# Optimization experiments

Measured on AMD Instinct MI355X. Metric: run time of the kernel, lower is better.

## Reference

```python
"""Hybrid decoder block: parallel head groups (Hymba-style) of FoX forgetting attention and xLSTM mLSTM,
then a SwiGLU FFN, then a Gemma-3n-style gated per-layer input embedding.

Inputs:  x (BATCH, SEQ, D_MODEL) float32, p (DEPTH, BATCH, SEQ, PLE_DIM) float32, per-layer weights stacked on a leading DEPTH axis.
Output:  (BATCH, SEQ, D_MODEL).
"""
import jax, jax.numpy as jnp
from jax import lax
import numpy as np

D_MODEL = 2048
BATCH = 4
SEQ = 4096
DEPTH = 1

PLE_DIM = 256
ATTN_HEADS = 8
ATTN_HEAD_DIM = 128
ATTN_BLOCK = 128
MLSTM_HEADS = 4
MLSTM_QK_DIM = 128
MLSTM_V_DIM = 256
MLSTM_CHUNK = 64
CONV_WIDTH = 4
ATTN_WIDTH = ATTN_HEADS * ATTN_HEAD_DIM
MLSTM_QK_WIDTH = MLSTM_HEADS * MLSTM_QK_DIM
MLSTM_WIDTH = MLSTM_HEADS * MLSTM_V_DIM
MIX_WIDTH = ATTN_WIDTH + MLSTM_WIDTH
D_FF = -(-8 * D_MODEL // (3 * 256)) * 256
IN_WIDTHS = (ATTN_WIDTH, ATTN_WIDTH, ATTN_WIDTH, ATTN_HEADS,
             MLSTM_QK_WIDTH, MLSTM_QK_WIDTH, MLSTM_WIDTH, MLSTM_HEADS, MLSTM_HEADS, MLSTM_WIDTH)
IN_COLS = sum(IN_WIDTHS)
EPS = 1e-6


def rms_norm(u, w):
    uf = u.astype(jnp.float32)
    y = uf * lax.rsqrt(jnp.mean(uf * uf, axis=-1, keepdims=True) + EPS)
    return y.astype(u.dtype) * w


def causal_dwconv(u, w, b):
    K, C = w.shape
    out = lax.conv_general_dilated(u, w[:, None, :], window_strides=(1,), padding=[(K - 1, 0)],
                                   dimension_numbers=('NWC', 'WIO', 'NWC'), feature_group_count=C)
    return out + b


def forgetting_attention(q, k, v, logf):
    B, S, H, d = q.shape
    q = q.transpose(0, 2, 1, 3)
    k = k.transpose(0, 2, 1, 3)
    v = v.transpose(0, 2, 1, 3)
    c = jnp.cumsum(logf, axis=1).transpose(0, 2, 1)
    kpos = jnp.arange(S)
    scale = d ** -0.5

    def block(bi):
        start = bi * ATTN_BLOCK
        qb = lax.dynamic_slice_in_dim(q, start, ATTN_BLOCK, axis=2)
        cb = lax.dynamic_slice_in_dim(c, start, ATTN_BLOCK, axis=2)
        s = jnp.einsum('bhqd,bhkd->bhqk', qb, k).astype(jnp.float32) * scale
        s = s + cb[..., :, None] - c[..., None, :]
        qpos = start + jnp.arange(ATTN_BLOCK)
        s = jnp.where(kpos[None, :] <= qpos[:, None], s, -jnp.inf)
        pr = jax.nn.softmax(s, axis=-1).astype(v.dtype)
        return jnp.einsum('bhqk,bhkd->bhqd', pr, v)

    o = lax.map(block, jnp.arange(S // ATTN_BLOCK))
    return o.transpose(1, 0, 3, 2, 4).reshape(B, S, H * d)


def mlstm_chunkwise(q, k, v, i_pre, logf):
    B, H, S, dk = q.shape
    dv = v.shape[-1]
    L = MLSTM_CHUNK
    NC = S // L
    qc = jnp.moveaxis(q.reshape(B, H, NC, L, dk), 2, 0)
    kc = jnp.moveaxis(k.reshape(B, H, NC, L, dk), 2, 0)
    vc = jnp.moveaxis(v.reshape(B, H, NC, L, dv), 2, 0)
    ic = jnp.moveaxis(i_pre.reshape(B, H, NC, L), 2, 0)
    fc = jnp.moveaxis(logf.reshape(B, H, NC, L), 2, 0)
    causal = jnp.tril(jnp.ones((L, L), dtype=bool))

    def step(carry, xs):
        C, n, m = carry
        qt, kt, vt, it, ft = xs
        b = jnp.cumsum(ft, axis=-1)
        D = b[..., :, None] - b[..., None, :] + it[..., None, :]
        D = jnp.where(causal, D, -jnp.inf)
        inter = b + m[..., None]
        m_t = jnp.maximum(inter, jnp.max(D, axis=-1))
        w_intra = jnp.exp(D - m_t[..., None])
        w_inter = jnp.exp(inter - m_t)
        s_qk = jnp.einsum('bhtd,bhsd->bhts', qt, kt) * w_intra
        num = jnp.einsum('bhts,bhsv->bhtv', s_qk, vt) + w_inter[..., None] * jnp.einsum('bhvd,bhtd->bhtv', C, qt)
        den = jnp.sum(s_qk, axis=-1) + w_inter * jnp.einsum('bhd,bhtd->bht', n, qt)
        h = num / jnp.maximum(jnp.abs(den), jnp.exp(-m_t))[..., None]
        bL = b[..., -1]
        g = bL[..., None] - b + it
        m_new = jnp.maximum(bL + m, jnp.max(g, axis=-1))
        ws = jnp.exp(g - m_new[..., None])
        wc = jnp.exp(bL + m - m_new)
        C_new = wc[..., None, None] * C + jnp.einsum('bhs,bhsv,bhsd->bhvd', ws, vt, kt)
        n_new = wc[..., None] * n + jnp.einsum('bhs,bhsd->bhd', ws, kt)
        return (C_new, n_new, m_new), h

    init = (jnp.zeros((B, H, dv, dk), jnp.float32), jnp.zeros((B, H, dk), jnp.float32), jnp.zeros((B, H), jnp.float32))
    _, hs = lax.scan(step, init, (qc, kc, vc, ic, fc))
    return jnp.moveaxis(hs, 0, 2).reshape(B, H, S, dv)


def setup_inputs(seed: int = 0) -> dict:
    key = jax.random.key(seed)
    ks = jax.random.split(key, 24)
    f32 = jnp.float32

    def nrm(k, shape, scale):
        return jax.random.normal(k, shape, f32) * scale

    def gain(k, shape):
        return 1.0 + 0.01 * jax.random.normal(k, shape, f32)

    return {
        'x': nrm(ks[0], (BATCH, SEQ, D_MODEL), 1.0),
        'p': nrm(ks[1], (DEPTH, BATCH, SEQ, PLE_DIM), 1.0),
        'w_norm_mix': gain(ks[2], (DEPTH, D_MODEL)),
        'w_in': nrm(ks[3], (DEPTH, D_MODEL, IN_COLS), D_MODEL ** -0.5),
        'fox_f_bias': jnp.linspace(1.0, 5.0, ATTN_HEADS, dtype=f32)[None, :] + nrm(ks[4], (DEPTH, ATTN_HEADS), 0.1),
        'q_norm_w': gain(ks[5], (DEPTH, ATTN_HEAD_DIM)),
        'k_norm_w': gain(ks[6], (DEPTH, ATTN_HEAD_DIM)),
        'mlstm_conv_w': nrm(ks[7], (DEPTH, CONV_WIDTH, 2 * MLSTM_QK_WIDTH), CONV_WIDTH ** -0.5),
        'mlstm_conv_b': nrm(ks[8], (DEPTH, 2 * MLSTM_QK_WIDTH), 0.01),
        'mlstm_i_bias': nrm(ks[9], (DEPTH, MLSTM_HEADS), 0.1),
        'mlstm_f_bias': jnp.linspace(3.0, 6.0, MLSTM_HEADS, dtype=f32)[None, :] + nrm(ks[10], (DEPTH, MLSTM_HEADS), 0.1),
        'mlstm_out_norm_w': gain(ks[11], (DEPTH, MLSTM_WIDTH)),
        'w_out': nrm(ks[12], (DEPTH, MIX_WIDTH, D_MODEL), MIX_WIDTH ** -0.5),
        'w_norm_ffn': gain(ks[13], (DEPTH, D_MODEL)),
        'w_ffn_gate': nrm(ks[14], (DEPTH, D_MODEL, D_FF), D_MODEL ** -0.5),
        'w_ffn_up': nrm(ks[15], (DEPTH, D_MODEL, D_FF), D_MODEL ** -0.5),
        'w_ffn_down': nrm(ks[16], (DEPTH, D_FF, D_MODEL), D_FF ** -0.5),
        'w_norm_ple': gain(ks[17], (DEPTH, D_MODEL)),
        'w_ple_gate': nrm(ks[18], (DEPTH, D_MODEL, D_MODEL), D_MODEL ** -0.5),
        'w_ple_proj': nrm(ks[19], (DEPTH, PLE_DIM, D_MODEL), PLE_DIM ** -0.5),
        'w_ple_post_norm': gain(ks[20], (DEPTH, D_MODEL)),
    }


def reference(x, p, w_norm_mix, w_in, fox_f_bias, q_norm_w, k_norm_w, mlstm_conv_w, mlstm_conv_b,
              mlstm_i_bias, mlstm_f_bias, mlstm_out_norm_w, w_out, w_norm_ffn, w_ffn_gate, w_ffn_up,
              w_ffn_down, w_norm_ple, w_ple_gate, w_ple_proj, w_ple_post_norm):
    B, S, _ = x.shape
    f32 = jnp.float32
    split_points = np.cumsum(IN_WIDTHS)[:-1].tolist()
    for i in range(DEPTH):
        h = rms_norm(x, w_norm_mix[i])
        proj = h @ w_in[i]
        aq, ak, av, af, mq, mk, mv, mi, mf, mo = jnp.split(proj, split_points, axis=-1)

        aq = rms_norm(aq.reshape(B, S, ATTN_HEADS, ATTN_HEAD_DIM), q_norm_w[i])
        ak = rms_norm(ak.reshape(B, S, ATTN_HEADS, ATTN_HEAD_DIM), k_norm_w[i])
        av = av.reshape(B, S, ATTN_HEADS, ATTN_HEAD_DIM)
        a_logf = jax.nn.log_sigmoid(af.astype(f32) + fox_f_bias[i].astype(f32))
        attn_out = forgetting_attention(aq, ak, av, a_logf)

        mqk = jax.nn.silu(causal_dwconv(jnp.concatenate([mq, mk], axis=-1), mlstm_conv_w[i], mlstm_conv_b[i]))
        mq, mk = jnp.split(mqk, 2, axis=-1)
        mq = mq.reshape(B, S, MLSTM_HEADS, MLSTM_QK_DIM).transpose(0, 2, 1, 3).astype(f32) * (MLSTM_QK_DIM ** -0.5)
        mk = mk.reshape(B, S, MLSTM_HEADS, MLSTM_QK_DIM).transpose(0, 2, 1, 3).astype(f32)
        mv = mv.reshape(B, S, MLSTM_HEADS, MLSTM_V_DIM).transpose(0, 2, 1, 3).astype(f32)
        m_i = (mi.astype(f32) + mlstm_i_bias[i].astype(f32)).transpose(0, 2, 1)
        m_logf = jax.nn.log_sigmoid(mf.astype(f32) + mlstm_f_bias[i].astype(f32)).transpose(0, 2, 1)
        ht = mlstm_chunkwise(mq, mk, mv, m_i, m_logf)
        ht = rms_norm(ht.transpose(0, 2, 1, 3), jnp.ones((), f32)).reshape(B, S, MLSTM_WIDTH)
        mlstm_out = (ht.astype(x.dtype) * mlstm_out_norm_w[i]) * jax.nn.sigmoid(mo)

        x = x + jnp.concatenate([attn_out, mlstm_out], axis=-1) @ w_out[i]

        h2 = rms_norm(x, w_norm_ffn[i])
        x = x + (jax.nn.silu(h2 @ w_ffn_gate[i]) * (h2 @ w_ffn_up[i])) @ w_ffn_down[i]

        gate = jax.nn.sigmoid(rms_norm(x, w_norm_ple[i]) @ w_ple_gate[i])
        e = rms_norm(p[i] @ w_ple_proj[i], w_ple_post_norm[i])
        x = x + gate * e
    return x
```

## Files before the change

### kernel.hip

```cpp
#include <hip/hip_runtime.h>
#include <hip/hip_cooperative_groups.h>
#include <hip/hip_bf16.h>
#include <cstdio>
#include <cstdint>
namespace cg = cooperative_groups;

constexpr int NB = 4, SEQ = 4096, DM = 2048, MROWS = NB * SEQ;
constexpr int PLE = 256, AH = 8, MH = 4, DFF = 5632, INC = 6160;
constexpr int PROJ_LD = 6144, NIN = 6400;
constexpr int PC_AQ = 0, PC_AK = 1024, PC_AV = 2048, PC_MQ = 3072, PC_MK = 3584, PC_MV = 4096, PC_MO = 5120;
constexpr float EPS = 1e-6f;
constexpr float LOG2E = 1.4426950408889634f;

typedef unsigned short bf16_t;
typedef float f32x4 __attribute__((ext_vector_type(4)));
typedef float f32x2 __attribute__((ext_vector_type(2)));
typedef unsigned u32x4 __attribute__((ext_vector_type(4)));
typedef unsigned u32x2 __attribute__((ext_vector_type(2)));
typedef __bf16 bf16x2_t __attribute__((ext_vector_type(2)));
__device__ __forceinline__ unsigned cvtpk2(float lo, float hi) { f32x2 v = {lo, hi}; bf16x2_t b = __builtin_convertvector(v, bf16x2_t); return __builtin_bit_cast(unsigned, b); }
__device__ __forceinline__ float bflo(unsigned w) { return __uint_as_float(w << 16); }
__device__ __forceinline__ float bfhi(unsigned w) { return __uint_as_float(w & 0xffff0000u); }
__device__ __forceinline__ float sigmoidf_(float x) { return __builtin_amdgcn_rcpf(1.f + __expf(-x)); }
namespace pg8 {
#define PG8_LAS __attribute__((address_space(3)))
typedef unsigned short bf16_t;
typedef short bf16x8 __attribute__((ext_vector_type(8)));
typedef float f32x4 __attribute__((ext_vector_type(4)));
typedef unsigned u32x4 __attribute__((ext_vector_type(4)));
constexpr int BM = 256, BK = 64, HALF = 128, HTB = HALF * BK * 2  , STAGE_BYTES = 8 * HTB, NXCD = 8, WGM = 8;

__host__ __device__ __forceinline__ int lds_byte(int r, int c) { const int st = (r >> 4) * 2 + (c >> 5), rr = r & 15, cc = c & 31, ob = rr * 64 + cc * 2; return st * 1024 + (ob ^ (((ob >> 9) & 1) << 5)); }
__host__ __device__ __forceinline__ void stage_rc(int b, int& R, int& C) { const int st = b / 1024, sb = b % 1024, swz = sb ^ (((sb >> 9) & 1) << 5); R = (st >> 1) * 16 + swz / 64; C = (st & 1) * 32 + (swz % 64) / 2; }
__host__ __device__ __forceinline__ int perm32(int rho) { const int n = rho >> 4, i = rho & 15; return 8 * (i >> 2) + 4 * n + (i & 3); }

struct Unit { int pm, pn; };
struct Gemm { const bf16_t* A; const bf16_t* Bt; int M, N, K; };

struct StaticOrder {
    int nM, nN, nwg, G, c;
    __host__ __device__ void init(int M, int N, int G_, int c_) { nM = M / BM; nN = N / BM; nwg = nM * nN; G = G_; c = c_; }
    __host__ __device__ bool next(int i, Unit& u) const {
        const long L = (long)i * G + c; if (L >= nwg) return false;
        int wgid = (int)L; { const int q = nwg / NXCD, r = nwg % NXCD, xcd = wgid % NXCD, off = wgid / NXCD; wgid = (xcd < r ? xcd * (q + 1) : r * (q + 1) + (xcd - r) * q) + off; }
        const int nig = WGM * nN, gid = wgid / nig, fm = gid * WGM, gsz = (nM - fm) < WGM ? (nM - fm) : WGM;
        u.pm = fm + ((wgid % nig) % gsz); u.pn = (wgid % nig) / gsz; return true;
    }
    __device__ __forceinline__ void a_ready(const Unit&) const {}
    __device__ __forceinline__ void done(const Unit&) const {}
};
__device__ __forceinline__ unsigned cvt_pk_bf16(float lo, float hi) { return ::cvtpk2(lo, hi); }
__device__ __forceinline__ float sumsq4(f32x4 v) { return (v[0] * v[0] + v[1] * v[1]) + (v[2] * v[2] + v[3] * v[3]); }
__device__ __forceinline__ void atomic_add_f32(float* p, float v) { __hip_atomic_fetch_add(p, v, __ATOMIC_RELAXED, __HIP_MEMORY_SCOPE_AGENT); }

struct EpiProj {
    static constexpr bool PERM = true, AFTER_DRAIN = false;
    bf16_t* O; float* G;
    __device__ __forceinline__ void operator()(const f32x4 (&acc)[2][2][4][2], const Unit& u, int wr, int wc, int fr, int fq) const {
        const int row0 = u.pm * BM + wr * 64 + fr;
        if (u.pn < 24) {
            const int col0 = u.pn * BM + wc * 32 + 8 * fq;
#pragma unroll
            for (int ai = 0; ai < 2; ++ai)
#pragma unroll
                for (int m = 0; m < 4; ++m) { bf16_t* rowp = O + (size_t)(row0 + ai * HALF + m * 16) * 6144 + col0;
#pragma unroll
                    for (int bj = 0; bj < 2; ++bj) { const f32x4 v0 = acc[ai][bj][m][0], v1 = acc[ai][bj][m][1];
                        u32x4 w; w.x = cvt_pk_bf16(v0[0], v0[1]); w.y = cvt_pk_bf16(v0[2], v0[3]); w.z = cvt_pk_bf16(v1[0], v1[1]); w.w = cvt_pk_bf16(v1[2], v1[3]);
                        *(u32x4*)(rowp + bj * HALF) = w; } }
        } else if (wc == 0) {
            if (fq < 2) {
#pragma unroll
                for (int ai = 0; ai < 2; ++ai)
#pragma unroll
                    for (int m = 0; m < 4; ++m) { float* gp = G + (size_t)(row0 + ai * HALF + m * 16) * 16 + 8 * fq;
                        *(f32x4*)(gp) = acc[ai][0][m][0]; *(f32x4*)(gp + 4) = acc[ai][0][m][1]; }
            }
        }
    }
};
struct EpiE {
    static constexpr bool PERM = true, AFTER_DRAIN = false;
    bf16_t* O; float* ss;
    __device__ __forceinline__ void operator()(const f32x4 (&acc)[2][2][4][2], const Unit& u, int wr, int wc, int fr, int fq) const {
        const int row0 = u.pm * BM + wr * 64 + fr, col0 = u.pn * BM + wc * 32 + 8 * fq;
#pragma unroll
        for (int ai = 0; ai < 2; ++ai)
#pragma unroll
            for (int m = 0; m < 4; ++m) { const int row = row0 + ai * HALF + m * 16; bf16_t* rowp = O + (size_t)row * 2048 + col0; float s = 0.f;
#pragma unroll
                for (int bj = 0; bj < 2; ++bj) { const f32x4 v0 = acc[ai][bj][m][0], v1 = acc[ai][bj][m][1]; s += sumsq4(v0) + sumsq4(v1);
                    u32x4 w; w.x = cvt_pk_bf16(v0[0], v0[1]); w.y = cvt_pk_bf16(v0[2], v0[3]); w.z = cvt_pk_bf16(v1[0], v1[1]); w.w = cvt_pk_bf16(v1[2], v1[3]);
                    *(u32x4*)(rowp + bj * HALF) = w; }
                s += __shfl_xor(s, 16); s += __shfl_xor(s, 32);
                if (fq == 0) atomic_add_f32(ss + row, s); }
    }
};
struct EpiRes {
    static constexpr bool PERM = false, AFTER_DRAIN = false;
    const float* xin; float* xout; bf16_t* xn; const float* wn; float* ss;
    __device__ __forceinline__ void operator()(const f32x4 (&acc)[2][2][4][2], const Unit& u, int wr, int wc, int fr, int fq) const {
        const int row0 = u.pm * BM + wr * 64 + fr, col0 = u.pn * BM + wc * 32 + 4 * fq;
        f32x4 wv[2][2];
#pragma unroll
        for (int bj = 0; bj < 2; ++bj)
#pragma unroll
            for (int n = 0; n < 2; ++n) wv[bj][n] = *(const f32x4*)(wn + col0 + bj * HALF + n * 16);
#pragma unroll
        for (int ai = 0; ai < 2; ++ai)
#pragma unroll
            for (int m = 0; m < 4; ++m) { const int row = row0 + ai * HALF + m * 16; const size_t off = (size_t)row * 2048 + col0; float s = 0.f;
#pragma unroll
                for (int bj = 0; bj < 2; ++bj)
#pragma unroll
                    for (int n = 0; n < 2; ++n) { const size_t o2 = off + bj * HALF + n * 16; const f32x4 v = *(const f32x4*)(xin + o2) + acc[ai][bj][m][n];
                        *(f32x4*)(xout + o2) = v; s += sumsq4(v); const f32x4 y = v * wv[bj][n];
                        u32x2 w; w.x = cvt_pk_bf16(y[0], y[1]); w.y = cvt_pk_bf16(y[2], y[3]); *(u32x2*)(xn + o2) = w; }
                s += __shfl_xor(s, 16); s += __shfl_xor(s, 32);
                if (fq == 0) atomic_add_f32(ss + row, s); }
    }
};
struct EpiSwiGLU {
    static constexpr bool PERM = true, AFTER_DRAIN = false;
    bf16_t* O; const float* ss;
    __device__ __forceinline__ void operator()(const f32x4 (&acc)[2][2][4][2], const Unit& u, int wr, int wc, int fr, int fq) const {
        const int row0 = u.pm * BM + wr * 64 + fr, col0 = u.pn * HALF + wc * 32 + 8 * fq;
#pragma unroll
        for (int ai = 0; ai < 2; ++ai)
#pragma unroll
            for (int m = 0; m < 4; ++m) { const int row = row0 + ai * HALF + m * 16; const float rs = __builtin_amdgcn_rsqf(ss[row] * (1.f / 2048.f) + 1e-6f);
                float r[8];
#pragma unroll
                for (int n = 0; n < 2; ++n)
#pragma unroll
                    for (int e = 0; e < 4; ++e) { const float g = acc[ai][0][m][n][e] * rs, up = acc[ai][1][m][n][e] * rs; r[n * 4 + e] = g * __builtin_amdgcn_rcpf(1.f + __expf(-g)) * up; }
                u32x4 w; w.x = cvt_pk_bf16(r[0], r[1]); w.y = cvt_pk_bf16(r[2], r[3]); w.z = cvt_pk_bf16(r[4], r[5]); w.w = cvt_pk_bf16(r[6], r[7]);
                *(u32x4*)(O + (size_t)row * 5632 + col0) = w; }
    }
};
struct EpiFinal {
    static constexpr bool PERM = false, AFTER_DRAIN = false;
    float* out; const bf16_t* eraw; const float* wpost; const float* ss3; const float* ssE;
    __device__ __forceinline__ void operator()(const f32x4 (&acc)[2][2][4][2], const Unit& u, int wr, int wc, int fr, int fq) const {
        const int row0 = u.pm * BM + wr * 64 + fr, col0 = u.pn * BM + wc * 32 + 4 * fq;
        f32x4 wv[2][2];
#pragma unroll
        for (int bj = 0; bj < 2; ++bj)
#pragma unroll
            for (int n = 0; n < 2; ++n) wv[bj][n] = *(const f32x4*)(wpost + col0 + bj * HALF + n * 16);
#pragma unroll
        for (int ai = 0; ai < 2; ++ai)
#pragma unroll
            for (int m = 0; m < 4; ++m) { const int row = row0 + ai * HALF + m * 16; const size_t off = (size_t)row * 2048 + col0;
                const float rs = __builtin_amdgcn_rsqf(ss3[row] * (1.f / 2048.f) + 1e-6f), re = __builtin_amdgcn_rsqf(ssE[row] * (1.f / 2048.f) + 1e-6f);
#pragma unroll
                for (int bj = 0; bj < 2; ++bj)
#pragma unroll
                    for (int n = 0; n < 2; ++n) { const size_t o2 = off + bj * HALF + n * 16; const f32x4 x2 = *(const f32x4*)(out + o2); const u32x2 ew = *(const u32x2*)(eraw + o2);
                        const f32x4 a = acc[ai][bj][m][n] * rs; f32x4 e = {::bflo(ew.x), ::bfhi(ew.x), ::bflo(ew.y), ::bfhi(ew.y)}; e = e * re * wv[bj][n];
                        f32x4 o; o[0] = x2[0] + ::sigmoidf_(a[0]) * e[0]; o[1] = x2[1] + ::sigmoidf_(a[1]) * e[1]; o[2] = x2[2] + ::sigmoidf_(a[2]) * e[2]; o[3] = x2[3] + ::sigmoidf_(a[3]) * e[3];
                        *(f32x4*)(out + o2) = o; } }
    }
};
template <class Epi, class Sched, bool ALIGN_EPI = false, bool SP2 = false>
__device__ __forceinline__ void gemm_phase(PG8_LAS unsigned char* lds, const Gemm g, const Sched& S, const Epi& E) {
    int tid0_ = threadIdx.x; asm volatile("" : "+v"(tid0_));
    const int tid = tid0_, wid = __builtin_amdgcn_readfirstlane(tid >> 6), lane = tid & 63, wr = wid >> 2, wc = wid & 3, fr = lane & 15, fq = lane >> 4;
    int K0_ = g.K; asm volatile("" : "+s"(K0_));
    const int K = K0_, nt = K / BK;
    unsigned voffA[2], voffB[2];
#pragma unroll
    for (int i = 0; i < 2; ++i) { int R, C; stage_rc(tid * 16 + i * 8192, R, C); const int Rb = Epi::PERM ? ((R & ~31) + perm32(R & 31)) : R;
        voffA[i] = (unsigned)(R * K + C) * 2u; voffB[i] = (unsigned)(Rb * K + C) * 2u; }
    const size_t kstep = (size_t)(BK * 2);
    const size_t hstep = (size_t)HALF * K * 2;
    const size_t tstep = 2 * hstep;
    const unsigned ldsw = (unsigned)wid * 1024u;
    const int aoff = lds_byte(wr * 64 + fr, fq * 8), boff = lds_byte(wc * 32 + fr, fq * 8);
#define PG8_SA(b, h) (((b) * 2 + (h)) * HTB)
#define PG8_SB(b, h) ((4 + (b) * 2 + (h)) * HTB)
#define PG8_STAGE(bufoff, gbase, voff) do { _Pragma("unroll") for (int _i = 0; _i < 2; ++_i) \
        __builtin_amdgcn_global_load_lds((const unsigned*)((const char*)(gbase) + (voff)[_i]), (PG8_LAS unsigned*)(lds + (bufoff) + ldsw + _i * 8192), 16, 0, 0); } while (0)
#define PG8_LDA(dst, b, h) do { _Pragma("unroll") for (int m = 0; m < 4; ++m) _Pragma("unroll") for (int k = 0; k < 2; ++k) dst[m][k] = *(const PG8_LAS bf16x8*)(lds + PG8_SA(b, h) + aoff + m * 2048 + k * 1024); } while (0)
#define PG8_LDB(dst, b, h) do { _Pragma("unroll") for (int n = 0; n < 2; ++n) _Pragma("unroll") for (int k = 0; k < 2; ++k) dst[n][k] = *(const PG8_LAS bf16x8*)(lds + PG8_SB(b, h) + boff + n * 2048 + k * 1024); } while (0)
#define PG8_MMA(ai, bj, At, Bt) do { __builtin_amdgcn_s_setprio(1); _Pragma("unroll") for (int m = 0; m < 4; ++m) _Pragma("unroll") for (int n = 0; n < 2; ++n) _Pragma("unroll") for (int k = 0; k < 2; ++k) \
        acc[ai][bj][m][n] = __builtin_amdgcn_mfma_f32_16x16x32_bf16(Bt[n][k], At[m][k], acc[ai][bj][m][n], 0, 0, 0); __builtin_amdgcn_s_setprio(0); } while (0)
#define PG8_WAIT_V(n) asm volatile("s_waitcnt vmcnt(" #n ")" ::: "memory")
#define PG8_WAIT_L(n) asm volatile("s_waitcnt lgkmcnt(" #n ")" ::: "memory")
#define PG8_BAR __builtin_amdgcn_s_barrier()
#define PG8_SCHED __builtin_amdgcn_sched_barrier(0)
    Unit cur, nxt; int ui = 0;
    if (!S.next(0, cur)) return;
    f32x4 acc[2][2][4][2];
#pragma unroll
    for (int a = 0; a < 2; ++a)
#pragma unroll
        for (int b = 0; b < 2; ++b)
#pragma unroll
            for (int m = 0; m < 4; ++m)
#pragma unroll
                for (int n = 0; n < 2; ++n) acc[a][b][m][n] = (f32x4){0.f, 0.f, 0.f, 0.f};
    bf16x8 At[4][2], B0[2][2], B1[2][2];
    const char* cA = (const char*)g.A + (size_t)cur.pm * tstep; const char* cB = (const char*)g.Bt + (size_t)cur.pn * tstep;
    S.a_ready(cur);
    if constexpr (SP2) {
        PG8_STAGE(PG8_SB(0, 0), cB, voffB); PG8_STAGE(PG8_SB(0, 1), cB + hstep, voffB); PG8_STAGE(PG8_SA(0, 0), cA, voffA); PG8_STAGE(PG8_SA(0, 1), cA + hstep, voffA);
        if (wr == 1) PG8_BAR;
        PG8_WAIT_V(2); PG8_BAR;
        PG8_STAGE(PG8_SB(1, 0), cB + kstep, voffB); PG8_STAGE(PG8_SA(1, 0), cA + kstep, voffA); PG8_STAGE(PG8_SB(1, 1), cB + hstep + kstep, voffB);
        PG8_WAIT_V(6); PG8_BAR;
    } else {
        PG8_STAGE(PG8_SB(0, 0), cB, voffB); PG8_STAGE(PG8_SA(0, 0), cA, voffA); PG8_STAGE(PG8_SB(0, 1), cB + hstep, voffB); PG8_STAGE(PG8_SA(0, 1), cA + hstep, voffA);
        if (wr == 1) PG8_BAR;
        PG8_WAIT_V(4); PG8_BAR;
        PG8_STAGE(PG8_SB(1, 0), cB + kstep, voffB); PG8_STAGE(PG8_SA(1, 0), cA + kstep, voffA); PG8_STAGE(PG8_SB(1, 1), cB + hstep + kstep, voffB);
        PG8_WAIT_V(6); PG8_BAR;
    }
    for (;;) {
        const bool has_next = S.next(ui + 1, nxt);
        const char* nA = has_next ? (const char*)g.A + (size_t)nxt.pm * tstep : cA; const char* nB = has_next ? (const char*)g.Bt + (size_t)nxt.pn * tstep : cB;
        for (int t = 0; t < nt; t += 2) {
            const bool last = (t == nt - 2);
            const char* a1 = cA + (size_t)(t + 1) * kstep;
            const char* a2 = last ? nA : cA + (size_t)(t + 2) * kstep; const char* b2 = last ? nB : cB + (size_t)(t + 2) * kstep;
            const char* a3 = a2 + kstep; const char* b3 = b2 + kstep;
            if (last && has_next) S.a_ready(nxt);
            if constexpr (SP2) {
            PG8_LDB(B0, 0, 0); PG8_LDB(B1, 0, 1); PG8_SCHED; PG8_LDA(At, 0, 0); PG8_STAGE(PG8_SA(1, 1), a1 + hstep, voffA);
            PG8_WAIT_V(8); PG8_WAIT_L(0); PG8_BAR; PG8_MMA(0, 0, At, B0); PG8_MMA(0, 1, At, B1); PG8_BAR; PG8_SCHED;
            PG8_LDA(At, 0, 1); PG8_STAGE(PG8_SB(0, 0), b2, voffB); PG8_STAGE(PG8_SB(0, 1), b2 + hstep, voffB); PG8_STAGE(PG8_SA(0, 0), a2, voffA);
            PG8_WAIT_V(8); PG8_WAIT_L(0); PG8_BAR; PG8_MMA(1, 0, At, B0); PG8_MMA(1, 1, At, B1); PG8_BAR; PG8_SCHED;
            PG8_LDB(B0, 1, 0); PG8_LDB(B1, 1, 1); PG8_SCHED; PG8_LDA(At, 1, 0); PG8_STAGE(PG8_SA(0, 1), a2 + hstep, voffA);
            PG8_WAIT_V(8); PG8_WAIT_L(0); PG8_BAR; PG8_MMA(0, 0, At, B0); PG8_MMA(0, 1, At, B1); PG8_BAR; PG8_SCHED;
            PG8_LDA(At, 1, 1); PG8_STAGE(PG8_SB(1, 0), b3, voffB); PG8_STAGE(PG8_SB(1, 1), b3 + hstep, voffB); PG8_STAGE(PG8_SA(1, 0), a3, voffA);
            PG8_WAIT_V(8); PG8_WAIT_L(0); PG8_BAR; PG8_MMA(1, 0, At, B0); PG8_MMA(1, 1, At, B1); PG8_BAR; PG8_SCHED;
            } else {
            PG8_LDB(B0, 0, 0); PG8_SCHED; PG8_LDA(At, 0, 0); PG8_STAGE(PG8_SA(1, 1), a1 + hstep, voffA);
            PG8_WAIT_L(8); PG8_BAR; PG8_WAIT_L(0); PG8_MMA(0, 0, At, B0); PG8_BAR; PG8_SCHED;
            PG8_LDB(B1, 0, 1); PG8_STAGE(PG8_SB(0, 0), b2, voffB);
            PG8_BAR; PG8_WAIT_L(0); PG8_MMA(0, 1, At, B1); PG8_BAR;
            PG8_LDA(At, 0, 1); PG8_STAGE(PG8_SA(0, 0), a2, voffA);
            PG8_BAR; PG8_WAIT_L(0); PG8_MMA(1, 0, At, B0); PG8_BAR; PG8_SCHED;
            PG8_STAGE(PG8_SB(0, 1), b2 + hstep, voffB);
            PG8_WAIT_V(6); PG8_BAR; PG8_MMA(1, 1, At, B1); PG8_BAR;
            PG8_LDB(B0, 1, 0); PG8_SCHED; PG8_LDA(At, 1, 0); PG8_STAGE(PG8_SA(0, 1), a2 + hstep, voffA);
            PG8_WAIT_L(8); PG8_BAR; PG8_WAIT_L(0); PG8_MMA(0, 0, At, B0); PG8_BAR; PG8_SCHED;
            PG8_LDB(B1, 1, 1); PG8_STAGE(PG8_SB(1, 0), b3, voffB);
            PG8_BAR; PG8_WAIT_L(0); PG8_MMA(0, 1, At, B1); PG8_BAR;
            PG8_LDA(At, 1, 1); PG8_STAGE(PG8_SA(1, 0), a3, voffA);
            PG8_BAR; PG8_WAIT_L(0); PG8_MMA(1, 0, At, B0); PG8_BAR; PG8_SCHED;
            PG8_STAGE(PG8_SB(1, 1), b3 + hstep, voffB);
            PG8_WAIT_V(6); PG8_BAR; PG8_MMA(1, 1, At, B1); PG8_BAR;
            }
        }
        if constexpr (ALIGN_EPI) { if (wr == 0) PG8_BAR; }
        if constexpr (!Epi::AFTER_DRAIN) { E(acc, cur, wr, wc, fr, fq); S.done(cur); }
        if (!has_next) break;
#pragma unroll
        for (int a = 0; a < 2; ++a)
#pragma unroll
            for (int b = 0; b < 2; ++b)
#pragma unroll
                for (int m = 0; m < 4; ++m)
#pragma unroll
                    for (int n = 0; n < 2; ++n) acc[a][b][m][n] = (f32x4){0.f, 0.f, 0.f, 0.f};
        cur = nxt; cA = nA; cB = nB; ++ui;
        if constexpr (ALIGN_EPI) { if (wr == 1) PG8_BAR; }
    }
    PG8_WAIT_V(0);
    if constexpr (!ALIGN_EPI) { if (wr == 0) PG8_BAR; }
    PG8_BAR;
    if constexpr (Epi::AFTER_DRAIN) { E.fused(acc, cur, wr, wc, fr, fq, lds, wid, lane); S.done(cur); }
#undef PG8_SA
#undef PG8_SB
#undef PG8_STAGE
#undef PG8_LDA
#undef PG8_LDB
#undef PG8_MMA
#undef PG8_WAIT_V
#undef PG8_WAIT_L
#undef PG8_BAR
#undef PG8_SCHED
}
}
namespace fa {
using bf16 = __hip_bfloat16;
typedef short bf16x8 __attribute__((ext_vector_type(8)));
typedef short s16x4 __attribute__((ext_vector_type(4)));
typedef float f32x16 __attribute__((ext_vector_type(16)));
constexpr int D = 128, NW = 8, QBLK = 32, KVBLK = 64, QB = NW * QBLK;
constexpr int SHM_V = KVBLK * D * 2, SHM_K = KVBLK * D * 2;
constexpr int OFF_WS = 2 * SHM_V + 2 * SHM_K, OFF_CK = OFF_WS + NW * 64 * 4, LDS_BYTES = OFF_CK + 2 * 64 * 4;
constexpr float SCALE = 0.08838834764831845f;
constexpr float THR = 8.f;

#define KSWZ(row, colB) ((row) * 256 + ((colB) ^ (((row) & 7) << 4)))
#define SBAR() __builtin_amdgcn_sched_barrier(0)
__device__ __forceinline__ int v_st(int k, int c) { const int kk = (k & ~0xC) | ((k & 4) << 1) | ((k & 8) >> 1); return ((kk >> 3) * 4 + (c >> 5)) * 512 + ((kk & 7) * 32 + (c & 31)) * 2; }
__device__ __forceinline__ int v_rd_base(int lane) { return ((lane & 3) << 3) | (((lane >> 2) & 3) << 6) | (((lane >> 4) & 1) << 5) | (((lane >> 5) & 1) << 8); }
constexpr int v_rd_off(int d0, int ks, int half) { return d0 * 512 + ks * 4096 + half * 2048; }
__device__ __forceinline__ int crow(int r, int hi) { return (r & 3) + 8 * (r >> 2) + 4 * hi; }
__device__ __forceinline__ unsigned cvtpk(float lo, float hi) { return ::cvtpk2(lo, hi); }
__device__ __forceinline__ bf16x8 load8(const bf16* p) { return *reinterpret_cast<const bf16x8*>(p); }
template <int MODE> __device__ __forceinline__ void mask_tile(f32x16& p0, f32x16& p1, int dq) {
    const float NEG = MODE == 0 ? -__builtin_inff() : 0.f;
#pragma unroll
    for (int r = 0; r < 16; ++r) {
        const int c = (r & 3) + 8 * (r >> 2);
        if (dq - c < 0) p0[r] = NEG;
        if (dq - c - 32 < 0) p1[r] = NEG;
    }
}
__device__ __forceinline__ void partialSM(f32x16& p0, f32x16& p1, float& m_reg, float& mn, float& alpha) {
    float pmax = p0[0]; for (int r = 1; r < 16; ++r) pmax = fmaxf(pmax, p0[r]); for (int r = 0; r < 16; ++r) pmax = fmaxf(pmax, p1[r]);
    { auto rr = __builtin_amdgcn_permlane32_swap(__float_as_uint(pmax), __float_as_uint(pmax), false, false);
      pmax = fmaxf(__uint_as_float(rr[0]), __uint_as_float(rr[1])); }
    constexpr float C2 = 1.4426950408889634f * SCALE;
    if (__builtin_expect(__all((pmax - m_reg) * SCALE <= THR), 1)) { mn = m_reg; alpha = 1.f; }
    else { mn = fmaxf(m_reg, pmax); alpha = __builtin_amdgcn_exp2f((m_reg - mn) * C2); m_reg = mn; }
    const float mnL = -mn * C2;
    for (int r = 0; r < 16; ++r) p0[r] = fmaf(p0[r], C2, mnL); for (int r = 0; r < 16; ++r) p1[r] = fmaf(p1[r], C2, mnL);
    for (int r = 0; r < 16; ++r) p0[r] = __builtin_amdgcn_exp2f(p0[r]);
}
#define PK4(P, B_, OUT) do { unsigned a0 = cvtpk(P[B_+0], P[B_+1]), a1 = cvtpk(P[B_+2], P[B_+3]);                          \
        unsigned b0 = cvtpk(P[B_+4], P[B_+5]), b1 = cvtpk(P[B_+6], P[B_+7]);                                             \
        auto r0 = __builtin_amdgcn_permlane32_swap(a0, b0, false, false); auto r1 = __builtin_amdgcn_permlane32_swap(a1, b1, false, false); \
        u32x4 w = {r0[0], r1[0], r0[1], r1[1]}; OUT = *reinterpret_cast<bf16x8*>(&w); } while (0)
__device__ __forceinline__ void finishSM(f32x16& p0, f32x16& p1, float alpha, float& l_reg, bf16x8& pa0, bf16x8& pa1, bf16x8& pa2, bf16x8& pa3) {
    for (int r = 0; r < 16; ++r) p1[r] = __builtin_amdgcn_exp2f(p1[r]);
    float ps = 0; for (int r = 0; r < 16; ++r) ps += p0[r]; for (int r = 0; r < 16; ++r) ps += p1[r];
    { auto rr = __builtin_amdgcn_permlane32_swap(__float_as_uint(ps), __float_as_uint(ps), false, false);
      ps = __uint_as_float(rr[0]) + __uint_as_float(rr[1]); }
    l_reg = l_reg * alpha + ps;
    PK4(p0, 0, pa0); PK4(p0, 8, pa1); PK4(p1, 0, pa2); PK4(p1, 8, pa3);
}
__device__ __forceinline__ void linScale(f32x16& p0, f32x16& p1, float fr) {
    for (int r = 0; r < 16; ++r) p0[r] *= fr; for (int r = 0; r < 16; ++r) p1[r] *= fr;
}
__device__ __forceinline__ void linFinish(f32x16& p0, f32x16& p1, float& l_reg, bf16x8& pa0, bf16x8& pa1, bf16x8& pa2, bf16x8& pa3) {
    float ps = 0; for (int r = 0; r < 16; ++r) ps += p0[r]; for (int r = 0; r < 16; ++r) ps += p1[r];
    { auto rr = __builtin_amdgcn_permlane32_swap(__float_as_uint(ps), __float_as_uint(ps), false, false);
      ps = __uint_as_float(rr[0]) + __uint_as_float(rr[1]); }
    l_reg += ps;
    PK4(p0, 0, pa0); PK4(p0, 8, pa1); PK4(p1, 0, pa2); PK4(p1, 8, pa3);
}
#undef PK4
template <int KB, int MODE>
__device__ __forceinline__ void qkt(f32x16& p0, f32x16& p1, const char* K_lds, const float* ckl, int r32, int hi, const bf16x8* qr) {
    if constexpr (MODE == 0) {
        const float* c = ckl + KB * 64 + 4 * hi;
#pragma unroll
        for (int g = 0; g < 4; ++g) { const f32x4 a = *(const f32x4*)(c + 8 * g), b = *(const f32x4*)(c + 32 + 8 * g);
            p0[4 * g + 0] = a[0]; p0[4 * g + 1] = a[1]; p0[4 * g + 2] = a[2]; p0[4 * g + 3] = a[3];
            p1[4 * g + 0] = b[0]; p1[4 * g + 1] = b[1]; p1[4 * g + 2] = b[2]; p1[4 * g + 3] = b[3]; }
    } else { p0 = f32x16{}; p1 = f32x16{}; }
    const char* kb[4];
#pragma unroll
    for (int dd = 0; dd < 4; ++dd) kb[dd] = K_lds + KB * SHM_K + KSWZ(r32, (dd * 16 + hi * 8) * 2);
#pragma unroll
    for (int d0 = 0; d0 < 8; ++d0) { const char* a = kb[d0 & 3] + (d0 >> 2) * 128;
        bf16x8 b0 = *reinterpret_cast<const bf16x8*>(a);
        bf16x8 b1 = *reinterpret_cast<const bf16x8*>(a + 32 * 256);
        p0 = __builtin_amdgcn_mfma_f32_32x32x16_bf16(b0, qr[d0], p0, 0, 0, 0);
        p1 = __builtin_amdgcn_mfma_f32_32x32x16_bf16(b1, qr[d0], p1, 0, 0, 0); }
}
template <int VB>
__device__ __forceinline__ void pv_tile(f32x16* o, int vb0, bf16x8 pa0, bf16x8 pa1, bf16x8 pa2, bf16x8 pa3) {
#define TRRD(dst, off) asm volatile("ds_read_b64_tr_b16 %0, %1 offset:%2" : "=&v"(dst) : "v"(vb0), "i"(off) : "memory")
#define PV_D0(d0) do { s16x4 l0, l1, l2, l3, h0, h1, h2, h3; constexpr int b_ = VB * SHM_V + v_rd_off(d0, 0, 0);     \
        TRRD(l0, b_); TRRD(h0, b_ + 2048); TRRD(l1, b_ + 4096); TRRD(h1, b_ + 6144); TRRD(l2, b_ + 8192); TRRD(h2, b_ + 10240); TRRD(l3, b_ + 12288); TRRD(h3, b_ + 14336); \
        asm volatile("s_waitcnt lgkmcnt(0)" ::: "memory"); SBAR();                 \
        o[d0] = __builtin_amdgcn_mfma_f32_32x32x16_bf16(pa0, (bf16x8){l0[0], l0[1], l0[2], l0[3], h0[0], h0[1], h0[2], h0[3]}, o[d0], 0, 0, 0);   \
        o[d0] = __builtin_amdgcn_mfma_f32_32x32x16_bf16(pa1, (bf16x8){l1[0], l1[1], l1[2], l1[3], h1[0], h1[1], h1[2], h1[3]}, o[d0], 0, 0, 0);   \
        o[d0] = __builtin_amdgcn_mfma_f32_32x32x16_bf16(pa2, (bf16x8){l2[0], l2[1], l2[2], l2[3], h2[0], h2[1], h2[2], h2[3]}, o[d0], 0, 0, 0);   \
        o[d0] = __builtin_amdgcn_mfma_f32_32x32x16_bf16(pa3, (bf16x8){l3[0], l3[1], l3[2], l3[3], h3[0], h3[1], h3[2], h3[3]}, o[d0], 0, 0, 0); } while (0)
    PV_D0(0); PV_D0(1); PV_D0(2); PV_D0(3);
#undef PV_D0
#undef TRRD
}

struct BlockRef { const bf16* Q; const bf16* K; const bf16* V; bf16* O; const float* aux; int P0; };
constexpr int AUX_MEXP = 65536, AUX_AREF = 131072;
template <int MODE> struct Pitch { static constexpr int qp = MODE ? 512 : 6144, kp = MODE ? 512 : 6144, vp = 6144, op = MODE ? 1024 : 2048; };
struct Seam { bf16x8 qr[8]; bf16x8 st_v0, st_v1, st_k0, st_k1; float st_c; };
#define ROWK(R, PM, k0, rr) ((R).K + (size_t)(k0) * Pitch<PM>::kp + (unsigned)(((rr) * Pitch<PM>::kp) + sc))
#define ROWV(R, PM, k0, rr) ((R).V + (size_t)(k0) * Pitch<PM>::vp + (unsigned)(((rr) * Pitch<PM>::vp) + sc))
#define VMW() asm volatile("s_waitcnt vmcnt(0)" ::: "memory")
#define VMWN(n) asm volatile("s_waitcnt vmcnt(%0)" :: "i"(n) : "memory")
#define SLOAD_H(R, PM, k0) do { S.st_v0 = load8(ROWV(R, PM, k0, sr)); S.st_v1 = load8(ROWV(R, PM, k0, 32 + sr));              \
                         S.st_k0 = load8(ROWK(R, PM, k0, sr)); S.st_k1 = load8(ROWK(R, PM, k0, 32 + sr));                \
                         if constexpr (PM == 0) S.st_c = (R).aux[(k0) + (tid & 63)]; } while (0)
#define SWRITE_HK(bf) do { *(bf16x8*)(K_lds + (bf) * SHM_K + kws) = S.st_k0; *(bf16x8*)(K_lds + (bf) * SHM_K + kws + 32 * 256) = S.st_k1; \
                           if constexpr (MODE == 0) { if (tid < 64) ckl[(bf) * 64 + tid] = S.st_c; } } while (0)
#define SWRITE_HV(bf) do { *(bf16x8*)(V_lds + (bf) * SHM_V + vst0) = S.st_v0; *(bf16x8*)(V_lds + (bf) * SHM_V + vst1) = S.st_v1; } while (0)
#define SWRITE_H(bf) do { SWRITE_HV(bf); SWRITE_HK(bf); } while (0)
template <int MODE>
__device__ __forceinline__ void attn_prime(const BlockRef& cur, char* lds, Seam& S) {
    const int tid = threadIdx.x, wid = __builtin_amdgcn_readfirstlane(tid >> 6), lane = tid & 63, r32 = lane & 31, hi = lane >> 5;
    const int sr = tid >> 4, sc = (tid & 15) * 8, kws = KSWZ(sr, sc * 2), vst0 = v_st(sr, sc), vst1 = v_st(32 + sr, sc); char* V_lds = lds; char* K_lds = lds + 2 * SHM_V; float* ckl = (float*)(lds + OFF_CK);
#pragma unroll
    for (int d0 = 0; d0 < 8; ++d0) S.qr[d0] = load8(cur.Q + (size_t)(cur.P0 + wid * QBLK) * Pitch<MODE>::qp + (unsigned)(r32 * Pitch<MODE>::qp + d0 * 16 + hi * 8));
    SLOAD_H(cur, MODE, 0); VMW(); SWRITE_H(0);
    __syncthreads();
}
template <int MODE>
__device__ __forceinline__ void attn_block(const BlockRef& cur, const BlockRef& nxt, char* lds, Seam& S) {
    int tid0_ = threadIdx.x; asm volatile("" : "+v"(tid0_));
    const int tid = tid0_, wid = __builtin_amdgcn_readfirstlane(tid >> 6), lane = tid & 63, r32 = lane & 31, hi = lane >> 5;
    const int NT = cur.P0 / KVBLK + 4;
    const int qlo = cur.P0 + wid * QBLK, qm = qlo + r32 - 4 * hi;
    char* V_lds = lds; char* K_lds = lds + 2 * SHM_V;
    float* ws = (float*)(lds + OFF_WS) + wid * 64; float* li_l = ws, * al_l = ws + 32; float* ckl = (float*)(lds + OFF_CK);
    float m_reg = -1e30f, l_reg = 0; f32x16 o[4] = {};
    const int sr = tid >> 4, sc = (tid & 15) * 8, vst0 = v_st(sr, sc), vst1 = v_st(32 + sr, sc), kws = KSWZ(sr, sc * 2);
    const int vb0 = (int)(uintptr_t)V_lds + v_rd_base(lane);
    float m2row = 0.f; if constexpr (MODE == 1) m2row = cur.aux[qlo + r32];
#define RESC(a) do { if constexpr (MODE == 0) { if (__any((a) < 1.f)) { if (hi == 0) al_l[r32] = (a); asm volatile("s_waitcnt lgkmcnt(0)" ::: "memory");              \
                     for (int d_ = 0; d_ < 4; ++d_) for (int r = 0; r < 16; ++r) o[d_][r] *= al_l[crow(r, hi)]; } } } while (0)
#define KBASE(t) ((t) * KVBLK)
    f32x16 p0, p1; float mn, al; bf16x8 pa0, pa1, pa2, pa3;
#define STEP(t, BUF, LASTCHK) do {                                                                                               \
        float ar = 0.f; if constexpr (MODE == 1) ar = cur.aux[AUX_AREF + (t)];                                                    \
        const bool last_ = LASTCHK && ((t) + 1 >= NT);                                                                            \
        if (last_) { SLOAD_H(nxt, MODE, 0); } else { SLOAD_H(cur, MODE, KBASE((t) + 1)); }                                         \
        SBAR(); qkt<BUF, MODE>(p0, p1, K_lds, ckl, r32, hi, S.qr); SBAR();                                                          \
        if (last_) { _Pragma("unroll") for (int d0 = 0; d0 < 8; ++d0) S.qr[d0] = load8(nxt.Q + (size_t)(nxt.P0 + wid * QBLK) * Pitch<MODE>::qp + (unsigned)(r32 * Pitch<MODE>::qp + d0 * 16 + hi * 8)); SBAR(); } \
        { const int kb_ = KBASE(t); if (kb_ + KVBLK - 1 > qlo) mask_tile<MODE>(p0, p1, qm - kb_); }                               \
        if constexpr (MODE == 0) { partialSM(p0, p1, m_reg, mn, al); RESC(al); finishSM(p0, p1, al, l_reg, pa0, pa1, pa2, pa3); }    \
        else { linScale(p0, p1, __builtin_amdgcn_exp2f(ar - m2row)); linFinish(p0, p1, l_reg, pa0, pa1, pa2, pa3); }               \
        SBAR(); pv_tile<BUF>(o, vb0, pa0, pa1, pa2, pa3); SBAR();                                                                 \
        VMW(); SWRITE_H((BUF) ^ 1);                                                                                               \
        __syncthreads(); } while (0)
    for (int t = 0; t < NT; t += 2) { STEP(t, 0, false); STEP(t + 1, 1, true); }
    { float lv = l_reg; if constexpr (MODE == 1) lv = fmaxf(fabsf(l_reg), cur.aux[AUX_MEXP + qlo + r32]);
      if (hi == 0) li_l[r32] = lv; }
    asm volatile("s_waitcnt lgkmcnt(0)" ::: "memory");
    float rli[16];
#pragma unroll
    for (int r = 0; r < 16; ++r) rli[r] = __builtin_amdgcn_rcpf(li_l[crow(r, hi)]);
    bf16* Ow = cur.O + (size_t)(qlo) * Pitch<MODE>::op;
#pragma unroll
    for (int r = 0; r < 16; ++r) { const int orow = crow(r, hi);
#pragma unroll
        for (int d0 = 0; d0 < 4; ++d0) { const float v = o[d0][r] * rli[r];
            const float vn = __shfl_xor(v, 1);
            if ((r32 & 1) == 0) *(unsigned*)(Ow + (unsigned)(orow * Pitch<MODE>::op + d0 * 32 + r32)) = cvtpk(v, vn); } }
    asm volatile("s_waitcnt lgkmcnt(0)" ::: "memory");
#undef RESC
#undef KBASE
#undef STEP
}
#undef ROWK
#undef ROWV
#undef VMW
#undef VMWN
#undef SLOAD_H
#undef SWRITE_HK
#undef SWRITE_HV
#undef SWRITE_H
#undef SBAR
#undef KSWZ
}
#define LAS __attribute__((address_space(3)))
#define GAS __attribute__((address_space(1)))
#define RLX_AGENT __ATOMIC_RELAXED, __HIP_MEMORY_SCOPE_AGENT
#define XB_TMO      128
#define XB_XCNT(j)  (256  + 64 * (j))
#define XB_XSUB(j)  (1280 + 64 * (j))
#define XB_XGEN(j)  (2304 + 64 * (j))
#define XB_TOP      3328
#define XB_TOPGEN   3392
#define XCD_BAR_WORDS 3456
#define XB_SPIN_CAP (1u << 18)

__device__ __forceinline__ unsigned xb_ld(unsigned* p)              { return __hip_atomic_load(p, __ATOMIC_RELAXED, __HIP_MEMORY_SCOPE_AGENT); }
__device__ __forceinline__ unsigned xb_add(unsigned* p, unsigned v) { return __hip_atomic_fetch_add(p, v, __ATOMIC_RELAXED, __HIP_MEMORY_SCOPE_AGENT); }
__device__ __forceinline__ unsigned xb_xcc_id() { return (unsigned)__builtin_amdgcn_s_getreg((3 << 11) | 20) & 0xFu; }
#define XB_SPIN(cond, bar) do { unsigned _sp = 0; while (cond) { __builtin_amdgcn_s_sleep(1); \
    if ((++_sp & 255u) == 0u) { if (xb_ld(&(bar)[XB_TMO])) break; if (_sp > XB_SPIN_CAP) { atomicAdd(&(bar)[XB_TMO], 1u); break; } } } } while (0)

struct XcdBarrier {
    unsigned* bar; unsigned x;
    volatile LAS unsigned* st;
};

__device__ __forceinline__ XcdBarrier xcd_barrier_post(unsigned* bar, volatile LAS unsigned* st) {
    XcdBarrier b; b.bar = bar; b.x = xb_xcc_id(); b.st = st;
    if (threadIdx.x == 0) (void)xb_add(&bar[XB_XCNT(b.x)], 1u);
    return b;
}
__device__ __forceinline__ void xcd_barrier_complete(unsigned* bar, unsigned x, unsigned& nloc, unsigned& nx) {
    const unsigned G = gridDim.x * gridDim.y * gridDim.z;
    unsigned sum, cnt, mine, sp = 0u;
    for (;;) {
        sum = 0u; cnt = 0u; mine = 0u;
#pragma unroll
        for (unsigned j = 0; j < 16; ++j) { const unsigned c = xb_ld(&bar[XB_XCNT(j)]); sum += c; cnt += (c > 0u) ? 1u : 0u; mine = (j == x) ? c : mine; }
        if (sum == G) break;
        __builtin_amdgcn_s_sleep(1);
        if ((++sp & 255u) == 0u) { if (xb_ld(&bar[XB_TMO])) break; if (sp > XB_SPIN_CAP) { atomicAdd(&bar[XB_TMO], 1u); break; } }
    }
    nloc = mine > 0u ? mine : 1u; nx = cnt > 0u ? cnt : 1u;
}

__device__ __forceinline__ void xcd_barrier(const XcdBarrier& b) {
    asm volatile("s_waitcnt vmcnt(0)" ::: "memory");
    __syncthreads();
    if (threadIdx.x == 0) {
        unsigned* bar = b.bar;
        __builtin_amdgcn_s_waitcnt(0);
        unsigned nloc = b.st[0], nx = b.st[1];
        if (nloc == 0u) { xcd_barrier_complete(bar, b.x, nloc, nx); b.st[0] = nloc; b.st[1] = nx; }
        const unsigned old = xb_add(&bar[XB_XSUB(b.x)], 1u);
        const unsigned gen = old / nloc;
        if (old + 1u == (gen + 1u) * nloc) {
            __builtin_amdgcn_fence(__ATOMIC_RELEASE, "agent");
            asm volatile("s_waitcnt vmcnt(0)" ::: "memory");
            const unsigned og = xb_add(&bar[XB_TOP], 1u);
            const unsigned tg = og / nx;
            if (og + 1u == (tg + 1u) * nx) xb_add(&bar[XB_TOPGEN], 1u);
            else XB_SPIN(xb_ld(&bar[XB_TOPGEN]) == tg, bar);
            __builtin_amdgcn_fence(__ATOMIC_ACQUIRE, "agent");
            xb_add(&bar[XB_XGEN(b.x)], 1u);
            asm volatile("s_waitcnt vmcnt(0)" ::: "memory");
        } else {
            XB_SPIN(xb_ld(&bar[XB_XGEN(b.x)]) == gen, bar);
            __builtin_amdgcn_fence(__ATOMIC_ACQUIRE, "agent");
            asm volatile("s_waitcnt vmcnt(0)" ::: "memory");
        }
    }
    __syncthreads();
}
constexpr int NWAVES = 8, NTHREADS = NWAVES * 64;
constexpr int LDS_BYTES = 131072 + 4096;
static_assert(fa::LDS_BYTES <= 131072, "attention scratch fits the ring region");
constexpr size_t MiB = 1u << 20;
constexpr size_t WS_SS = 0;
constexpr size_t WS_BAR = 512 * 1024;
constexpr size_t WS_G = 1 * MiB;
constexpr size_t WS_CK = 2 * MiB;
constexpr size_t WS_A2 = 2 * MiB + 512 * 1024, WS_M2 = WS_A2 + 256 * 1024, WS_MEXP = WS_M2 + 256 * 1024, WS_AREF = WS_MEXP + 256 * 1024;
static_assert((WS_MEXP - WS_M2) / 4 == fa::AUX_MEXP && (WS_AREF - WS_M2) / 4 == fa::AUX_AREF, "aux offsets");
constexpr size_t WS_WIN = 4 * MiB, WS_WO = 29 * MiB, WS_WGU = 37 * MiB, WS_WD = 81 * MiB, WS_WPG = 103 * MiB, WS_WPP = 111 * MiB;
constexpr size_t WS_R1 = 112 * MiB;
constexpr size_t WS_R2 = 304 * MiB;
constexpr size_t WS_R3 = 368 * MiB;
constexpr size_t WS_HB = WS_R3, WS_MQ = WS_R3 + 32 * MiB, WS_MK = WS_R3 + 48 * MiB;
constexpr size_t WS_ERAW = 432 * MiB, WS_END = 496 * MiB;

struct Args {
    const float *x, *p, *w_norm_mix, *w_in, *fox_f_bias, *q_norm_w, *k_norm_w, *conv_w, *conv_b, *mi_bias, *mf_bias, *out_norm_w, *w_out, *w_norm_ffn,
                *w_gate, *w_up, *w_down, *w_norm_ple, *w_ple_gate, *w_ple_proj, *w_ple_post;
    float* out; unsigned char* ws;
};

__device__ __forceinline__ float wave_sum(float v) {
#pragma unroll
    for (int o = 1; o < 64; o <<= 1) v += __shfl_xor(v, o);
    return v;
}
__device__ __forceinline__ int win_src_col(int d) {
    if (d < 3072) return d;
    if (d < 5120) return d + 8;
    if (d < 6144) return d + 16;
    if (d < 6152) return 3072 + (d - 6144);
    if (d < 6160) return 5128 + (d - 6152);
    return -1;
}
struct TItem { const float* src4; bf16_t* dst; int ld, K; };
__device__ __forceinline__ TItem p0_item(const Args& A, int it, int lane) {
    constexpr int I_IN = (DM / 64) * (NIN / 32), I_O = (DM / 64) * (DM / 32), I_GU = (DM / 64) * (2 * DFF / 32), I_D = (DFF / 64) * (DM / 32), I_PG = I_O;
    unsigned char* ws = A.ws; const int n4 = 4 * (lane & 7), kr = lane >> 3; TItem t; int r = it;
    if (r < I_IN) { const int nblk = NIN / 32, kb = r / nblk, nb = r % nblk; const int sc = win_src_col(nb * 32 + n4);
        t.src4 = sc >= 0 ? A.w_in + (size_t)(kb * 64 + kr) * INC + sc : nullptr; t.ld = INC; t.K = DM; t.dst = (bf16_t*)(ws + WS_WIN) + (size_t)(nb * 32) * DM + kb * 64; return t; } r -= I_IN;
    if (r < I_O) { const int nblk = DM / 32, kb = r / nblk, nb = r % nblk; t.src4 = A.w_out + (size_t)(kb * 64 + kr) * DM + nb * 32 + n4; t.ld = DM; t.K = DM; t.dst = (bf16_t*)(ws + WS_WO) + (size_t)(nb * 32) * DM + kb * 64; return t; } r -= I_O;
    if (r < I_GU) { const int nblk = 2 * DFF / 32, kb = r / nblk, nb = r % nblk; const int d = nb * 32, pn = d >> 8, j = d & 255;
        t.src4 = ((j < 128) ? A.w_gate + 128 * pn + j : A.w_up + 128 * pn + (j - 128)) + (size_t)(kb * 64 + kr) * DFF + n4; t.ld = DFF; t.K = DM; t.dst = (bf16_t*)(ws + WS_WGU) + (size_t)d * DM + kb * 64; return t; } r -= I_GU;
    if (r < I_D) { const int nblk = DM / 32, kb = r / nblk, nb = r % nblk; t.src4 = A.w_down + (size_t)(kb * 64 + kr) * DM + nb * 32 + n4; t.ld = DM; t.K = DFF; t.dst = (bf16_t*)(ws + WS_WD) + (size_t)(nb * 32) * DFF + kb * 64; return t; } r -= I_D;
    if (r < I_PG) { const int nblk = DM / 32, kb = r / nblk, nb = r % nblk; t.src4 = A.w_ple_gate + (size_t)(kb * 64 + kr) * DM + nb * 32 + n4; t.ld = DM; t.K = DM; t.dst = (bf16_t*)(ws + WS_WPG) + (size_t)(nb * 32) * DM + kb * 64; return t; } r -= I_PG;
    { const int nblk = DM / 32, kb = r / nblk, nb = r % nblk; t.src4 = A.w_ple_proj + (size_t)(kb * 64 + kr) * DM + nb * 32 + n4; t.ld = DM; t.K = PLE; t.dst = (bf16_t*)(ws + WS_WPP) + (size_t)(nb * 32) * PLE + kb * 64; return t; }
}
__device__ __forceinline__ void p0_item_load(const TItem& t, f32x4 (&v)[8]) {
#pragma unroll
    for (int i = 0; i < 8; ++i) v[i] = t.src4 ? *(const f32x4*)(t.src4 + (size_t)(8 * i) * t.ld) : (f32x4){0.f, 0.f, 0.f, 0.f};
}
__device__ __forceinline__ void p0_item_store(const TItem& t, const f32x4 (&v)[8], LAS float* scr, int lane) {
    const int n4 = 4 * (lane & 7), kr = lane >> 3;
#pragma unroll
    for (int i = 0; i < 8; ++i) { LAS float* d = scr + (kr + 8 * i) * 33 + n4; d[0] = v[i].x; d[1] = v[i].y; d[2] = v[i].z; d[3] = v[i].w; }
    asm volatile("s_waitcnt lgkmcnt(0)" ::: "memory");
    const int c = lane & 7;
#pragma unroll
    for (int j = 0; j < 4; ++j) { const int n = (lane >> 3) + 8 * j; const LAS float* s = scr + (8 * c) * 33 + n;
        u32x4 o; o.x = cvtpk2(s[0 * 33], s[1 * 33]); o.y = cvtpk2(s[2 * 33], s[3 * 33]); o.z = cvtpk2(s[4 * 33], s[5 * 33]); o.w = cvtpk2(s[6 * 33], s[7 * 33]);
        *(u32x4*)(t.dst + (size_t)n * t.K + 8 * c) = o; }
    asm volatile("s_waitcnt lgkmcnt(0)" ::: "memory");
}
__device__ __forceinline__ void p0_prologue(const Args& A, LAS unsigned char* lds, int gw, int NGW, int lane, int wave) {
    LAS float* scr = (LAS float*)(lds + wave * 16384);
    unsigned char* ws = A.ws;
    constexpr int NITEMS = (DM / 64) * (NIN / 32) + 2 * (DM / 64) * (DM / 32) + (DM / 64) * (2 * DFF / 32) + (DFF / 64) * (DM / 32) + (PLE / 64) * (DM / 32);
    if (gw < NITEMS) {
        TItem cur = p0_item(A, gw, lane); f32x4 v[8]; p0_item_load(cur, v);
        for (int it = gw; it < NITEMS; it += NGW) {
            const bool more = it + NGW < NITEMS; TItem nx = cur; f32x4 w[8];
            if (more) { nx = p0_item(A, it + NGW, lane); p0_item_load(nx, w); }
            p0_item_store(cur, v, scr, lane);
            if (more) { cur = nx;
#pragma unroll
                for (int i = 0; i < 8; ++i) v[i] = w[i]; }
        }
    }
    bf16_t* XN = (bf16_t*)(ws + WS_R2);
    f32x4 wv[8];
#pragma unroll
    for (int j = 0; j < 8; ++j) wv[j] = ((const f32x4*)A.w_norm_mix)[64 * j + lane];
    {
        f32x4 v[8];
#pragma unroll
        for (int j = 0; j < 8; ++j) v[j] = ((const f32x4*)(A.x + (size_t)gw * DM) + lane)[64 * j];
        for (int m = gw; m < MROWS; m += NGW) {
            f32x4 nv[8]; const bool more = m + NGW < MROWS;
            if (more) {
#pragma unroll
                for (int j = 0; j < 8; ++j) nv[j] = ((const f32x4*)(A.x + (size_t)(m + NGW) * DM) + lane)[64 * j]; }
            float s = 0.f;
#pragma unroll
            for (int j = 0; j < 8; ++j) s += (v[j].x * v[j].x + v[j].y * v[j].y) + (v[j].z * v[j].z + v[j].w * v[j].w);
            const float rs = 1.f / sqrtf(wave_sum(s) * (1.f / DM) + EPS);
            u32x2* o8 = (u32x2*)(XN + (size_t)m * DM) + lane;
#pragma unroll
            for (int j = 0; j < 8; ++j) { const f32x4 y = v[j] * rs * wv[j]; u32x2 w; w.x = cvtpk2(y.x, y.y); w.y = cvtpk2(y.z, y.w); o8[64 * j] = w; }
            if (more) {
#pragma unroll
                for (int j = 0; j < 8; ++j) v[j] = nv[j]; }
        }
    }
    bf16_t* PB = (bf16_t*)(ws + WS_R3);
    for (int m = gw; m < MROWS; m += NGW) { const f32x4 v = ((const f32x4*)(A.p + (size_t)m * PLE))[lane]; u32x2 w; w.x = cvtpk2(v.x, v.y); w.y = cvtpk2(v.z, v.w); ((u32x2*)(PB + (size_t)m * PLE))[lane] = w; }
    float* ss = (float*)(ws + WS_SS);
    for (int i = gw * 64 + lane; i < 3 * MROWS; i += NGW * 64) ss[i] = 0.f;
}
__device__ __forceinline__ float logsigf(float x) { return fminf(x, 0.f) - log1pf(expf(-fabsf(x))); }
__device__ __forceinline__ void scan_sequence(const Args& A, int v, LAS float* red) {
    const int tid = threadIdx.x, lane = tid & 63, wid = tid >> 6;
    const bool fox = v < NB * AH; int b, h;
    if (fox) { b = v / AH; h = v % AH; } else { const int u = v - NB * AH; b = u / MH; h = u % MH; }
    const float* Gp = (const float*)(A.ws + WS_G) + (size_t)(b * SEQ + 8 * tid) * 16;
    const int fcol = fox ? h : 12 + h; const float fb = fox ? A.fox_f_bias[h] : A.mf_bias[h];
    float lf[8]; float run = 0.f;
#pragma unroll
    for (int i = 0; i < 8; ++i) { run += logsigf(Gp[i * 16 + fcol] + fb); lf[i] = run; }
    float incl = run;
#pragma unroll
    for (int o = 1; o < 64; o <<= 1) { const float t = __shfl_up(incl, o); if (lane >= o) incl += t; }
    if (lane == 63) red[wid] = incl;
    __syncthreads();
    float base = incl - run;
    for (int w = 0; w < wid; ++w) base += red[w];
    if (fox) {
        float* CK = (float*)(A.ws + WS_CK) + (size_t)(b * AH + h) * SEQ + 8 * tid;
#pragma unroll
        for (int i = 0; i < 8; ++i) CK[i] = -(base + lf[i]) * 11.313708498984761f;
    } else {
        const float ib = A.mi_bias[h];
        float a[8], lm[8]; float rm = -__builtin_inff();
#pragma unroll
        for (int i = 0; i < 8; ++i) { a[i] = (Gp[i * 16 + 8 + h] + ib) - (base + lf[i]); rm = fmaxf(rm, a[i]); lm[i] = rm; }
        float im = rm;
#pragma unroll
        for (int o = 1; o < 64; o <<= 1) { const float t = __shfl_up(im, o); if (lane >= o) im = fmaxf(im, t); }
        if (lane == 63) red[8 + wid] = im;
        __syncthreads();
        float ex = __shfl_up(im, 1); if (lane == 0) ex = -__builtin_inff();
        for (int w = 0; w < wid; ++w) ex = fmaxf(ex, red[8 + w]);
        const size_t o0 = (size_t)(b * MH + h) * SEQ + 8 * tid;
        float* A2 = (float*)(A.ws + WS_A2) + o0; float* M2 = (float*)(A.ws + WS_M2) + o0; float* ME = (float*)(A.ws + WS_MEXP) + o0;
#pragma unroll
        for (int i = 0; i < 8; ++i) { const float Mt = fmaxf(0.f, fmaxf(ex, lm[i])); A2[i] = a[i] * LOG2E; M2[i] = Mt * LOG2E; ME[i] = expf(-((base + lf[i]) + Mt)); }
        float tm = rm; tm = fmaxf(tm, __shfl_xor(tm, 1)); tm = fmaxf(tm, __shfl_xor(tm, 2)); tm = fmaxf(tm, __shfl_xor(tm, 4));
        if ((lane & 7) == 0) ((float*)(A.ws + WS_AREF))[(b * MH + h) * SEQ + (tid >> 3)] = tm * LOG2E;
    }
}
__device__ __forceinline__ void unpack8(const u32x4 w, float (&f)[8]) { f[0] = bflo(w.x); f[1] = bfhi(w.x); f[2] = bflo(w.y); f[3] = bfhi(w.y); f[4] = bflo(w.z); f[5] = bfhi(w.z); f[6] = bflo(w.w); f[7] = bfhi(w.w); }
__device__ __forceinline__ u32x4 pack8f(const float (&f)[8]) { u32x4 w; w.x = cvtpk2(f[0], f[1]); w.y = cvtpk2(f[2], f[3]); w.z = cvtpk2(f[4], f[5]); w.w = cvtpk2(f[6], f[7]); return w; }
__device__ __forceinline__ void qk_norm_rows(const Args& A, int gw, int NGW, int lane) {
    bf16_t* PROJ = (bf16_t*)(A.ws + WS_R1);
    const int d0 = (8 * lane) & 127;
    float qw[8], kw[8];
#pragma unroll
    for (int i = 0; i < 8; ++i) { qw[i] = A.q_norm_w[d0 + i]; kw[i] = A.k_norm_w[d0 + i]; }
    for (int m = gw; m < MROWS; m += NGW) {
        bf16_t* p = PROJ + (size_t)m * PROJ_LD + 8 * lane;
        u32x4 raw[4];
#pragma unroll
        for (int j = 0; j < 4; ++j) raw[j] = *(const u32x4*)(p + 512 * j);
#pragma unroll
        for (int j = 0; j < 4; ++j) { float f[8]; unpack8(raw[j], f); float s = 0.f;
#pragma unroll
            for (int i = 0; i < 8; ++i) s += f[i] * f[i];
            s += __shfl_xor(s, 1); s += __shfl_xor(s, 2); s += __shfl_xor(s, 4); s += __shfl_xor(s, 8);
            const float rs = 1.f / sqrtf(s * (1.f / 128.f) + EPS);
#pragma unroll
            for (int i = 0; i < 8; ++i) f[i] = f[i] * rs * (j < 2 ? qw[i] : kw[i]);
            *(u32x4*)(p + 512 * j) = pack8f(f); }
    }
}
template <int KPART> __device__ __forceinline__ void mconv_rows(const Args& A, int gw, int NGW, int lane) {
    const bf16_t* PROJ = (const bf16_t*)(A.ws + WS_R1) + (KPART ? PC_MK : PC_MQ) + 8 * lane;
    bf16_t* OUT = (bf16_t*)(A.ws + (KPART ? WS_MK : WS_MQ)) + 8 * lane;
    const int c0 = KPART * 512 + 8 * lane, hh = lane >> 4;
    float w[4][8], bb[8];
#pragma unroll
    for (int j = 0; j < 4; ++j)
#pragma unroll
        for (int i = 0; i < 8; ++i) w[j][i] = A.conv_w[j * 1024 + c0 + i];
#pragma unroll
    for (int i = 0; i < 8; ++i) bb[i] = A.conv_b[c0 + i];
    for (int m = gw; m < MROWS; m += NGW) {
        const int t = m & (SEQ - 1), b = m / SEQ;
        float acc[8];
#pragma unroll
        for (int i = 0; i < 8; ++i) acc[i] = bb[i];
#pragma unroll
        for (int j = 0; j < 4; ++j) { if (t - 3 + j >= 0) { float f[8]; unpack8(*(const u32x4*)(PROJ + (size_t)(m - 3 + j) * PROJ_LD), f);
#pragma unroll
                for (int i = 0; i < 8; ++i) acc[i] = fmaf(w[j][i], f[i], acc[i]); } }
        float sc;
        if (KPART) { const int bh = b * MH + hh; sc = exp2f(((const float*)(A.ws + WS_A2))[(size_t)bh * SEQ + t] - ((const float*)(A.ws + WS_AREF))[bh * SEQ + (t >> 6)]); }
        else sc = 0.08838834764831845f;
#pragma unroll
        for (int i = 0; i < 8; ++i) acc[i] = acc[i] * sigmoidf_(acc[i]) * sc;
        *(u32x4*)(OUT + (size_t)m * 512) = pack8f(acc);
    }
}
__device__ __forceinline__ void mlstm_out_rows(const Args& A, int gw, int NGW, int lane) {
    const bf16_t* HB = (const bf16_t*)(A.ws + WS_HB) + 16 * lane;
    const bf16_t* MO = (const bf16_t*)(A.ws + WS_R1) + PC_MO + 16 * lane;
    bf16_t* MIX = (bf16_t*)(A.ws + WS_R2) + 1024 + 16 * lane;
    float ow[16];
#pragma unroll
    for (int i = 0; i < 16; ++i) ow[i] = A.out_norm_w[16 * lane + i];
    for (int m = gw; m < MROWS; m += NGW) {
        float h[16], g[16];
        { float f[8]; unpack8(*(const u32x4*)(HB + (size_t)m * 1024), f);
#pragma unroll
          for (int i = 0; i < 8; ++i) h[i] = f[i];
          unpack8(*(const u32x4*)(HB + (size_t)m * 1024 + 8), f);
#pragma unroll
          for (int i = 0; i < 8; ++i) h[8 + i] = f[i];
          unpack8(*(const u32x4*)(MO + (size_t)m * PROJ_LD), f);
#pragma unroll
          for (int i = 0; i < 8; ++i) g[i] = f[i];
          unpack8(*(const u32x4*)(MO + (size_t)m * PROJ_LD + 8), f);
#pragma unroll
          for (int i = 0; i < 8; ++i) g[8 + i] = f[i]; }
        float s = 0.f;
#pragma unroll
        for (int i = 0; i < 16; ++i) s += h[i] * h[i];
        s += __shfl_xor(s, 1); s += __shfl_xor(s, 2); s += __shfl_xor(s, 4); s += __shfl_xor(s, 8);
        const float rs = 1.f / sqrtf(s * (1.f / 256.f) + EPS);
        float o[8];
#pragma unroll
        for (int i = 0; i < 8; ++i) o[i] = h[i] * rs * ow[i] * sigmoidf_(g[i]);
        *(u32x4*)(MIX + (size_t)m * DM) = pack8f(o);
#pragma unroll
        for (int i = 0; i < 8; ++i) o[i] = h[8 + i] * rs * ow[8 + i] * sigmoidf_(g[8 + i]);
        *(u32x4*)(MIX + (size_t)m * DM + 8) = pack8f(o);
    }
}
__device__ __forceinline__ fa::BlockRef p3_mblock(const Args& A, int w, int i) {
    const int x = w & 15, g = w >> 4; fa::BlockRef r; const int b = g / MH, h = g % MH; const size_t row0 = (size_t)b * SEQ;
    r.Q = (const fa::bf16*)(A.ws + WS_MQ) + row0 * 512 + h * 128; r.K = (const fa::bf16*)(A.ws + WS_MK) + row0 * 512 + h * 128;
    r.V = (const fa::bf16*)(A.ws + WS_R1) + row0 * PROJ_LD + PC_MV + h * 256 + i * 128; r.O = (fa::bf16*)(A.ws + WS_HB) + row0 * 1024 + h * 256 + i * 128;
    r.aux = (const float*)(A.ws + WS_M2) + (size_t)g * SEQ; r.P0 = x * 256; return r;
}
__device__ __forceinline__ fa::BlockRef p3_fblock(const Args& A, int w, int i) {
    const int x = w & 15, g = w >> 4; fa::BlockRef r; const int bh = 2 * g + i, b = bh / AH, h = bh % AH; const size_t row0 = (size_t)b * SEQ;
    const fa::bf16* PROJ = (const fa::bf16*)(A.ws + WS_R1) + row0 * PROJ_LD + h * 128;
    r.Q = PROJ + PC_AQ; r.K = PROJ + PC_AK; r.V = PROJ + PC_AV; r.O = (fa::bf16*)(A.ws + WS_R2) + row0 * DM + h * 128;
    r.aux = (const float*)(A.ws + WS_CK) + (size_t)bh * SEQ; r.P0 = (15 - x) * 256; return r;
}

#ifndef ONLY
#define ONLY -1
#endif
#ifndef REP0
#define REP0 1
#endif
#ifndef REP1
#define REP1 1
#endif
#ifndef REP3
#define REP3 1
#endif
#ifndef REP6
#define REP6 1
#endif
#ifndef REP2B
#define REP2B 1
#endif
#ifndef REP4
#define REP4 1
#endif
#ifndef XSYNC
#define XSYNC 0
#endif
#ifndef SKIPMASK
#define SKIPMASK 0
#endif
#define PH(k) if constexpr (ONLY < 0 ? !((SKIPMASK >> (k)) & 1) : ONLY == (k))
template <class T> __device__ __forceinline__ T* as_global(T* p) { return (T*)(__attribute__((address_space(1))) T*)p; }
__device__ __forceinline__ Args load_args() {
#if defined(__HIP_DEVICE_COMPILE__)
    const __attribute__((address_space(4))) Args* ap = (const __attribute__((address_space(4))) Args*)__builtin_amdgcn_kernarg_segment_ptr();
    asm volatile("" : "+s"(ap));
    Args a = *ap;
#define FX(f) a.f = as_global(a.f)
    FX(x); FX(p); FX(w_norm_mix); FX(w_in); FX(fox_f_bias); FX(q_norm_w); FX(k_norm_w); FX(conv_w); FX(conv_b); FX(mi_bias); FX(mf_bias); FX(out_norm_w); FX(w_out); FX(w_norm_ffn);
    FX(w_gate); FX(w_up); FX(w_down); FX(w_norm_ple); FX(w_ple_gate); FX(w_ple_proj); FX(w_ple_post); FX(out); FX(ws);
#undef FX
    return a;
#else
    return Args{};
#endif
}
#define ARGS() load_args()
__global__ void __launch_bounds__(NTHREADS, 2) fwd_megakernel(Args Aunused) {
    extern __shared__ __attribute__((aligned(16))) unsigned char lds[];
    cg::grid_group grid = cg::this_grid();
    LAS unsigned char* ldsl = (LAS unsigned char*)lds;
    const int G = gridDim.x, bx = blockIdx.x, NGW = G * NWAVES;
#define LANEVARS() int tid_ = threadIdx.x; asm volatile("" : "+v"(tid_)); const int lane = tid_ & 63, wave = __builtin_amdgcn_readfirstlane(tid_ >> 6), gw = bx * NWAVES + wave; (void)lane; (void)gw

    if (threadIdx.x < 16) ((volatile LAS unsigned*)(ldsl + 131072))[threadIdx.x] = 0u;
    { unsigned* bw = (unsigned*)(ARGS().ws + WS_BAR); if (bx == 0) for (int i = threadIdx.x; i < XCD_BAR_WORDS; i += NTHREADS) bw[i] = 0u; }
    __syncthreads();
    PH(0) for (int rep = 0; rep < REP0; ++rep) { const Args A = ARGS(); LANEVARS(); p0_prologue(A, ldsl, gw, NGW, lane, wave); }
    grid.sync();
    XcdBarrier xbar = xcd_barrier_post((unsigned*)(ARGS().ws + WS_BAR), (volatile LAS unsigned*)(ldsl + 131072));
#define GRID_BAR() xcd_barrier(xbar)
    for (int rep = 0; rep < XSYNC; ++rep) GRID_BAR();
    PH(1) for (int rep = 0; rep < REP1; ++rep) { const Args A = ARGS(); unsigned char* ws = A.ws;
        pg8::Gemm g{(const bf16_t*)(ws + WS_R2), (const bf16_t*)(ws + WS_WIN), MROWS, NIN, DM}; pg8::StaticOrder S; S.init(MROWS, NIN, G, bx);
        pg8::EpiProj E{(bf16_t*)(ws + WS_R1), (float*)(ws + WS_G)};
        pg8::gemm_phase<pg8::EpiProj, pg8::StaticOrder, true, true>(ldsl, g, S, E);
    }
    PH(10) { const Args A = ARGS(); unsigned char* ws = A.ws; float* SS = (float*)(ws + WS_SS);
        pg8::Gemm g{(const bf16_t*)(ws + WS_R3), (const bf16_t*)(ws + WS_WPP), MROWS, DM, PLE}; pg8::StaticOrder S; S.init(MROWS, DM, G, bx);
        pg8::EpiE E{(bf16_t*)(ws + WS_ERAW), SS};
        pg8::gemm_phase<pg8::EpiE, pg8::StaticOrder, true, true>(ldsl, g, S, E);
    }
    GRID_BAR();
    PH(2) { const Args A = ARGS(); for (int v = bx; v < NB * AH + NB * MH; v += G) { scan_sequence(A, v, (LAS float*)ldsl); __syncthreads(); } }
    PH(2) { const Args A = ARGS(); LANEVARS(); qk_norm_rows(A, gw, NGW, lane); }
    PH(2) { const Args A = ARGS(); LANEVARS(); mconv_rows<0>(A, gw, NGW, lane); }
    GRID_BAR();
    PH(2) for (int rep = 0; rep < REP2B; ++rep) { const Args A = ARGS(); LANEVARS(); mconv_rows<1>(A, gw, NGW, lane); }
    GRID_BAR();
    PH(3) for (int rep = 0; rep < REP3; ++rep) for (int w = bx; w < 256; w += G) { const Args A = ARGS();
        fa::Seam S;
#ifndef NO_M1
        { fa::BlockRef c = p3_mblock(A, w, 0); fa::attn_prime<1>(c, (char*)lds, S);
#pragma nounroll
          for (int i = 0; i < 2; ++i) { const fa::BlockRef n = p3_mblock(A, w, 1); fa::attn_block<1>(c, n, (char*)lds, S); c = n; } }
        asm volatile("s_waitcnt vmcnt(0)" ::: "memory"); __syncthreads();
#endif
#ifndef NO_M0
        { fa::BlockRef c = p3_fblock(A, w, 0); fa::attn_prime<0>(c, (char*)lds, S);
#pragma nounroll
          for (int i = 0; i < 2; ++i) { const fa::BlockRef n = p3_fblock(A, w, 1); fa::attn_block<0>(c, n, (char*)lds, S); c = n; } }
#endif
        asm volatile("s_waitcnt vmcnt(0)" ::: "memory");
        __syncthreads();
    }
    GRID_BAR();
    PH(4) for (int rep = 0; rep < REP4; ++rep) { const Args A = ARGS(); LANEVARS(); mlstm_out_rows(A, gw, NGW, lane); }
    GRID_BAR();
    PH(5) { const Args A = ARGS(); unsigned char* ws = A.ws; float* SS = (float*)(ws + WS_SS);
        pg8::Gemm g{(const bf16_t*)(ws + WS_R2), (const bf16_t*)(ws + WS_WO), MROWS, DM, DM}; pg8::StaticOrder S; S.init(MROWS, DM, G, bx);
        pg8::EpiRes E{A.x, A.out, (bf16_t*)(ws + WS_R3), A.w_norm_ffn, SS + MROWS};
        pg8::gemm_phase<pg8::EpiRes, pg8::StaticOrder, true, true>(ldsl, g, S, E);
    }
    GRID_BAR();
    PH(6) for (int rep = 0; rep < REP6; ++rep) { const Args A = ARGS(); unsigned char* ws = A.ws; float* SS = (float*)(ws + WS_SS);
        pg8::Gemm g{(const bf16_t*)(ws + WS_R3), (const bf16_t*)(ws + WS_WGU), MROWS, 2 * DFF, DM}; pg8::StaticOrder S; S.init(MROWS, 2 * DFF, G, bx);
        pg8::EpiSwiGLU E{(bf16_t*)(ws + WS_R1), SS + MROWS};
        pg8::gemm_phase<pg8::EpiSwiGLU, pg8::StaticOrder, true, true>(ldsl, g, S, E);
    }
    GRID_BAR();
    PH(7) { const Args A = ARGS(); unsigned char* ws = A.ws; float* SS = (float*)(ws + WS_SS);
        pg8::Gemm g{(const bf16_t*)(ws + WS_R1), (const bf16_t*)(ws + WS_WD), MROWS, DM, DFF}; pg8::StaticOrder S; S.init(MROWS, DM, G, bx);
        pg8::EpiRes E{A.out, A.out, (bf16_t*)(ws + WS_R2), A.w_norm_ple, SS + 2 * MROWS};
        pg8::gemm_phase<pg8::EpiRes, pg8::StaticOrder, true, true>(ldsl, g, S, E);
    }
    GRID_BAR();
    PH(8) { const Args A = ARGS(); unsigned char* ws = A.ws; float* SS = (float*)(ws + WS_SS);
        pg8::Gemm g{(const bf16_t*)(ws + WS_R2), (const bf16_t*)(ws + WS_WPG), MROWS, DM, DM}; pg8::StaticOrder S; S.init(MROWS, DM, G, bx);
        pg8::EpiFinal E{A.out, (const bf16_t*)(ws + WS_ERAW), A.w_ple_post, SS + 2 * MROWS, SS};
        pg8::gemm_phase<pg8::EpiFinal, pg8::StaticOrder, true, true>(ldsl, g, S, E);
    }
}

extern "C" void kernel_launch(void* const* d_in, const int* in_sizes, int n_in, void* d_out, int out_size, void* d_ws, size_t ws_size, hipStream_t stream) {
    static int grid = 0;
    if (grid == 0) {
        if (n_in != 21 || in_sizes[0] != MROWS * DM || out_size != MROWS * DM || ws_size < WS_END) {
            fprintf(stderr, "kernel_launch: unexpected shapes (n_in %d, in0 %d, out %d, ws %zu; need ws >= %zu)\n", n_in, n_in > 0 ? in_sizes[0] : -1, out_size, ws_size, (size_t)WS_END); grid = -1; return; }
        int dev = 0, cus = 0, per_cu = 0;
        (void)hipGetDevice(&dev); (void)hipDeviceGetAttribute(&cus, hipDeviceAttributeMultiprocessorCount, dev);
        if (hipFuncSetAttribute((const void*)fwd_megakernel, hipFuncAttributeMaxDynamicSharedMemorySize, LDS_BYTES) != hipSuccess) { fprintf(stderr, "kernel_launch: hipFuncSetAttribute failed\n"); grid = -1; return; }
        if (hipOccupancyMaxActiveBlocksPerMultiprocessor(&per_cu, (const void*)fwd_megakernel, NTHREADS, LDS_BYTES) != hipSuccess || per_cu < 1) { fprintf(stderr, "kernel_launch: occupancy query says %d blocks per CU\n", per_cu); per_cu = 1; }
        (void)hipGetLastError();
        if (per_cu > 1) per_cu = 1;
        grid = cus * per_cu;
    }
    if (grid < 0) return;
    Args a{};
    a.x = (const float*)d_in[0]; a.p = (const float*)d_in[1]; a.w_norm_mix = (const float*)d_in[2]; a.w_in = (const float*)d_in[3]; a.fox_f_bias = (const float*)d_in[4];
    a.q_norm_w = (const float*)d_in[5]; a.k_norm_w = (const float*)d_in[6]; a.conv_w = (const float*)d_in[7]; a.conv_b = (const float*)d_in[8]; a.mi_bias = (const float*)d_in[9];
    a.mf_bias = (const float*)d_in[10]; a.out_norm_w = (const float*)d_in[11]; a.w_out = (const float*)d_in[12]; a.w_norm_ffn = (const float*)d_in[13]; a.w_gate = (const float*)d_in[14];
    a.w_up = (const float*)d_in[15]; a.w_down = (const float*)d_in[16]; a.w_norm_ple = (const float*)d_in[17]; a.w_ple_gate = (const float*)d_in[18]; a.w_ple_proj = (const float*)d_in[19];
    a.w_ple_post = (const float*)d_in[20];
    a.out = (float*)d_out; a.ws = (unsigned char*)d_ws;
    void* args[] = {&a};
    hipError_t e = hipLaunchCooperativeKernel((const void*)fwd_megakernel, dim3(grid), dim3(NTHREADS), args, LDS_BYTES, stream);
    if (e != hipSuccess) fprintf(stderr, "kernel_launch: cooperative launch failed: %s (grid %d)\n", hipGetErrorString(e), grid);
}
```

Before: 2.337 ms.

## Fold RMSNorm weights into GEMM weights and keep residual stream in bf16

Norm weights (mix, ffn, ple) are multiplied into the transposed weight matrices during the weight-prep phase. The per-row rsqrt scaling moves into the GEMM epilogues, so the pre-norm activations are stored unnormalized as bf16. Residual adds are seeded into the accumulator through a new init hook, and the intermediate residual stream becomes a single bf16 buffer instead of an fp32 output plus a bf16 normalized copy. This cuts epilogue memory traffic, in exchange for extra bf16 rounding of the residual and of the folded weights.

```diff
diff --git a/kernel.hip b/kernel.hip
--- a/kernel.hip
+++ b/kernel.hip
@@ -53,9 +53,22 @@
 __device__ __forceinline__ float sumsq4(f32x4 v) { return (v[0] * v[0] + v[1] * v[1]) + (v[2] * v[2] + v[3] * v[3]); }
 __device__ __forceinline__ void atomic_add_f32(float* p, float v) { __hip_atomic_fetch_add(p, v, __ATOMIC_RELAXED, __HIP_MEMORY_SCOPE_AGENT); }
 
+__device__ __forceinline__ void zero_acc(f32x4 (&acc)[2][2][4][2]) {
+#pragma unroll
+    for (int a = 0; a < 2; ++a)
+#pragma unroll
+        for (int b = 0; b < 2; ++b)
+#pragma unroll
+            for (int m = 0; m < 4; ++m)
+#pragma unroll
+                for (int n = 0; n < 2; ++n) acc[a][b][m][n] = (f32x4){0.f, 0.f, 0.f, 0.f};
+}
+#define PG8_ZERO_INIT __device__ __forceinline__ void init(f32x4 (&acc)[2][2][4][2], const Unit&, int, int, int, int) const { zero_acc(acc); }
+
 struct EpiProj {
     static constexpr bool PERM = true, AFTER_DRAIN = false;
-    bf16_t* O; float* G;
+    PG8_ZERO_INIT
+    bf16_t* O; float* G; const float* ss0;
     __device__ __forceinline__ void operator()(const f32x4 (&acc)[2][2][4][2], const Unit& u, int wr, int wc, int fr, int fq) const {
         const int row0 = u.pm * BM + wr * 64 + fr;
         if (u.pn < 24) {
@@ -63,9 +76,9 @@
 #pragma unroll
             for (int ai = 0; ai < 2; ++ai)
 #pragma unroll
-                for (int m = 0; m < 4; ++m) { bf16_t* rowp = O + (size_t)(row0 + ai * HALF + m * 16) * 6144 + col0;
-#pragma unroll
-                    for (int bj = 0; bj < 2; ++bj) { const f32x4 v0 = acc[ai][bj][m][0], v1 = acc[ai][bj][m][1];
+                for (int m = 0; m < 4; ++m) { const int row = row0 + ai * HALF + m * 16; const float rs = __builtin_amdgcn_rsqf(ss0[row] * (1.f / 2048.f) + 1e-6f); bf16_t* rowp = O + (size_t)row * 6144 + col0;
+#pragma unroll
+                    for (int bj = 0; bj < 2; ++bj) { const f32x4 v0 = acc[ai][bj][m][0] * rs, v1 = acc[ai][bj][m][1] * rs;
                         u32x4 w; w.x = cvt_pk_bf16(v0[0], v0[1]); w.y = cvt_pk_bf16(v0[2], v0[3]); w.z = cvt_pk_bf16(v1[0], v1[1]); w.w = cvt_pk_bf16(v1[2], v1[3]);
                         *(u32x4*)(rowp + bj * HALF) = w; } }
         } else if (wc == 0) {
@@ -73,14 +86,15 @@
 #pragma unroll
                 for (int ai = 0; ai < 2; ++ai)
 #pragma unroll
-                    for (int m = 0; m < 4; ++m) { float* gp = G + (size_t)(row0 + ai * HALF + m * 16) * 16 + 8 * fq;
-                        *(f32x4*)(gp) = acc[ai][0][m][0]; *(f32x4*)(gp + 4) = acc[ai][0][m][1]; }
+                    for (int m = 0; m < 4; ++m) { const int row = row0 + ai * HALF + m * 16; const float rs = __builtin_amdgcn_rsqf(ss0[row] * (1.f / 2048.f) + 1e-6f); float* gp = G + (size_t)row * 16 + 8 * fq;
+                        *(f32x4*)(gp) = acc[ai][0][m][0] * rs; *(f32x4*)(gp + 4) = acc[ai][0][m][1] * rs; }
             }
         }
     }
 };
 struct EpiE {
     static constexpr bool PERM = true, AFTER_DRAIN = false;
+    PG8_ZERO_INIT
     bf16_t* O; float* ss;
     __device__ __forceinline__ void operator()(const f32x4 (&acc)[2][2][4][2], const Unit& u, int wr, int wc, int fr, int fq) const {
         const int row0 = u.pm * BM + wr * 64 + fr, col0 = u.pn * BM + wc * 32 + 8 * fq;
@@ -96,32 +110,48 @@
                 if (fq == 0) atomic_add_f32(ss + row, s); }
     }
 };
-struct EpiRes {
-    static constexpr bool PERM = false, AFTER_DRAIN = false;
-    const float* xin; float* xout; bf16_t* xn; const float* wn; float* ss;
+template <bool XINB> struct EpiRes {
+    static constexpr bool PERM = true, AFTER_DRAIN = false;
+    const void* xin; bf16_t* xout; float* ss; int live;
+    __device__ __forceinline__ void init(f32x4 (&acc)[2][2][4][2], const Unit& u, int wr, int wc, int fr, int fq) const {
+        const int row0 = u.pm * BM + wr * 64 + fr, col0 = u.pn * BM + wc * 32 + 8 * fq;
+#pragma unroll
+        for (int ai = 0; ai < 2; ++ai)
+#pragma unroll
+            for (int m = 0; m < 4; ++m) { const size_t off = (size_t)(row0 + ai * HALF + m * 16) * 2048 + col0;
+#pragma unroll
+                for (int bj = 0; bj < 2; ++bj) {
+                    if constexpr (XINB) { const u32x4 w = *(const u32x4*)((const bf16_t*)xin + off + bj * HALF);
+                        acc[ai][bj][m][0] = (f32x4){::bflo(w.x), ::bfhi(w.x), ::bflo(w.y), ::bfhi(w.y)}; acc[ai][bj][m][1] = (f32x4){::bflo(w.z), ::bfhi(w.z), ::bflo(w.w), ::bfhi(w.w)}; }
+                    else { const float* rp = (const float*)xin + off + bj * HALF; acc[ai][bj][m][0] = *(const f32x4*)rp; acc[ai][bj][m][1] = *(const f32x4*)(rp + 4); } } }
+    }
     __device__ __forceinline__ void operator()(const f32x4 (&acc)[2][2][4][2], const Unit& u, int wr, int wc, int fr, int fq) const {
-        const int row0 = u.pm * BM + wr * 64 + fr, col0 = u.pn * BM + wc * 32 + 4 * fq;
-        f32x4 wv[2][2];
-#pragma unroll
-        for (int bj = 0; bj < 2; ++bj)
-#pragma unroll
-            for (int n = 0; n < 2; ++n) wv[bj][n] = *(const f32x4*)(wn + col0 + bj * HALF + n * 16);
+        if (!live) {
+#pragma unroll
+            for (int ai = 0; ai < 2; ++ai)
+#pragma unroll
+                for (int m = 0; m < 4; ++m)
+#pragma unroll
+                    for (int bj = 0; bj < 2; ++bj)
+#pragma unroll
+                        for (int n = 0; n < 2; ++n) asm volatile("" :: "v"(acc[ai][bj][m][n]));
+            return; }
+        const int row0 = u.pm * BM + wr * 64 + fr, col0 = u.pn * BM + wc * 32 + 8 * fq;
 #pragma unroll
         for (int ai = 0; ai < 2; ++ai)
 #pragma unroll
-            for (int m = 0; m < 4; ++m) { const int row = row0 + ai * HALF + m * 16; const size_t off = (size_t)row * 2048 + col0; float s = 0.f;
-#pragma unroll
-                for (int bj = 0; bj < 2; ++bj)
-#pragma unroll
-                    for (int n = 0; n < 2; ++n) { const size_t o2 = off + bj * HALF + n * 16; const f32x4 v = *(const f32x4*)(xin + o2) + acc[ai][bj][m][n];
-                        *(f32x4*)(xout + o2) = v; s += sumsq4(v); const f32x4 y = v * wv[bj][n];
-                        u32x2 w; w.x = cvt_pk_bf16(y[0], y[1]); w.y = cvt_pk_bf16(y[2], y[3]); *(u32x2*)(xn + o2) = w; }
+            for (int m = 0; m < 4; ++m) { const int row = row0 + ai * HALF + m * 16; bf16_t* rowp = xout + (size_t)row * 2048 + col0; float s = 0.f;
+#pragma unroll
+                for (int bj = 0; bj < 2; ++bj) { const f32x4 v0 = acc[ai][bj][m][0], v1 = acc[ai][bj][m][1]; s += sumsq4(v0) + sumsq4(v1);
+                    u32x4 w; w.x = cvt_pk_bf16(v0[0], v0[1]); w.y = cvt_pk_bf16(v0[2], v0[3]); w.z = cvt_pk_bf16(v1[0], v1[1]); w.w = cvt_pk_bf16(v1[2], v1[3]);
+                    *(u32x4*)(rowp + bj * HALF) = w; }
                 s += __shfl_xor(s, 16); s += __shfl_xor(s, 32);
                 if (fq == 0) atomic_add_f32(ss + row, s); }
     }
 };
 struct EpiSwiGLU {
     static constexpr bool PERM = true, AFTER_DRAIN = false;
+    PG8_ZERO_INIT
     bf16_t* O; const float* ss;
     __device__ __forceinline__ void operator()(const f32x4 (&acc)[2][2][4][2], const Unit& u, int wr, int wc, int fr, int fq) const {
         const int row0 = u.pm * BM + wr * 64 + fr, col0 = u.pn * HALF + wc * 32 + 8 * fq;
@@ -139,27 +169,30 @@
     }
 };
 struct EpiFinal {
-    static constexpr bool PERM = false, AFTER_DRAIN = false;
-    float* out; const bf16_t* eraw; const float* wpost; const float* ss3; const float* ssE;
+    static constexpr bool PERM = true, AFTER_DRAIN = false;
+    PG8_ZERO_INIT
+    float* out; const bf16_t* x2; const bf16_t* eraw; const float* wpost; const float* ss2; const float* ssE;
     __device__ __forceinline__ void operator()(const f32x4 (&acc)[2][2][4][2], const Unit& u, int wr, int wc, int fr, int fq) const {
-        const int row0 = u.pm * BM + wr * 64 + fr, col0 = u.pn * BM + wc * 32 + 4 * fq;
+        const int row0 = u.pm * BM + wr * 64 + fr, col0 = u.pn * BM + wc * 32 + 8 * fq;
         f32x4 wv[2][2];
 #pragma unroll
         for (int bj = 0; bj < 2; ++bj)
 #pragma unroll
-            for (int n = 0; n < 2; ++n) wv[bj][n] = *(const f32x4*)(wpost + col0 + bj * HALF + n * 16);
+            for (int n = 0; n < 2; ++n) wv[bj][n] = *(const f32x4*)(wpost + col0 + bj * HALF + n * 4);
 #pragma unroll
         for (int ai = 0; ai < 2; ++ai)
 #pragma unroll
             for (int m = 0; m < 4; ++m) { const int row = row0 + ai * HALF + m * 16; const size_t off = (size_t)row * 2048 + col0;
-                const float rs = __builtin_amdgcn_rsqf(ss3[row] * (1.f / 2048.f) + 1e-6f), re = __builtin_amdgcn_rsqf(ssE[row] * (1.f / 2048.f) + 1e-6f);
-#pragma unroll
-                for (int bj = 0; bj < 2; ++bj)
-#pragma unroll
-                    for (int n = 0; n < 2; ++n) { const size_t o2 = off + bj * HALF + n * 16; const f32x4 x2 = *(const f32x4*)(out + o2); const u32x2 ew = *(const u32x2*)(eraw + o2);
-                        const f32x4 a = acc[ai][bj][m][n] * rs; f32x4 e = {::bflo(ew.x), ::bfhi(ew.x), ::bflo(ew.y), ::bfhi(ew.y)}; e = e * re * wv[bj][n];
-                        f32x4 o; o[0] = x2[0] + ::sigmoidf_(a[0]) * e[0]; o[1] = x2[1] + ::sigmoidf_(a[1]) * e[1]; o[2] = x2[2] + ::sigmoidf_(a[2]) * e[2]; o[3] = x2[3] + ::sigmoidf_(a[3]) * e[3];
-                        *(f32x4*)(out + o2) = o; } }
+                const float rs = __builtin_amdgcn_rsqf(ss2[row] * (1.f / 2048.f) + 1e-6f), re = __builtin_amdgcn_rsqf(ssE[row] * (1.f / 2048.f) + 1e-6f);
+#pragma unroll
+                for (int bj = 0; bj < 2; ++bj) { const size_t o2 = off + bj * HALF; const u32x4 xw = *(const u32x4*)(x2 + o2), ew = *(const u32x4*)(eraw + o2);
+                    const f32x4 xa = {::bflo(xw.x), ::bfhi(xw.x), ::bflo(xw.y), ::bfhi(xw.y)}, xb = {::bflo(xw.z), ::bfhi(xw.z), ::bflo(xw.w), ::bfhi(xw.w)};
+                    f32x4 ea = {::bflo(ew.x), ::bfhi(ew.x), ::bflo(ew.y), ::bfhi(ew.y)}, eb = {::bflo(ew.z), ::bfhi(ew.z), ::bflo(ew.w), ::bfhi(ew.w)};
+                    ea = ea * re * wv[bj][0]; eb = eb * re * wv[bj][1];
+                    const f32x4 a0 = acc[ai][bj][m][0] * rs, a1 = acc[ai][bj][m][1] * rs; f32x4 o0, o1;
+#pragma unroll
+                    for (int e = 0; e < 4; ++e) { o0[e] = xa[e] + ::sigmoidf_(a0[e]) * ea[e]; o1[e] = xb[e] + ::sigmoidf_(a1[e]) * eb[e]; }
+                    *(f32x4*)(out + o2) = o0; *(f32x4*)(out + o2 + 4) = o1; } }
     }
 };
 template <class Epi, class Sched, bool ALIGN_EPI = false, bool SP2 = false>
@@ -192,14 +225,7 @@
     Unit cur, nxt; int ui = 0;
     if (!S.next(0, cur)) return;
     f32x4 acc[2][2][4][2];
-#pragma unroll
-    for (int a = 0; a < 2; ++a)
-#pragma unroll
-        for (int b = 0; b < 2; ++b)
-#pragma unroll
-            for (int m = 0; m < 4; ++m)
-#pragma unroll
-                for (int n = 0; n < 2; ++n) acc[a][b][m][n] = (f32x4){0.f, 0.f, 0.f, 0.f};
+    E.init(acc, cur, wr, wc, fr, fq);
     bf16x8 At[4][2], B0[2][2], B1[2][2];
     const char* cA = (const char*)g.A + (size_t)cur.pm * tstep; const char* cB = (const char*)g.Bt + (size_t)cur.pn * tstep;
     S.a_ready(cur);
@@ -256,14 +282,7 @@
         if constexpr (ALIGN_EPI) { if (wr == 0) PG8_BAR; }
         if constexpr (!Epi::AFTER_DRAIN) { E(acc, cur, wr, wc, fr, fq); S.done(cur); }
         if (!has_next) break;
-#pragma unroll
-        for (int a = 0; a < 2; ++a)
-#pragma unroll
-            for (int b = 0; b < 2; ++b)
-#pragma unroll
-                for (int m = 0; m < 4; ++m)
-#pragma unroll
-                    for (int n = 0; n < 2; ++n) acc[a][b][m][n] = (f32x4){0.f, 0.f, 0.f, 0.f};
+        E.init(acc, nxt, wr, wc, fr, fq);
         cur = nxt; cA = nA; cB = nB; ++ui;
         if constexpr (ALIGN_EPI) { if (wr == 1) PG8_BAR; }
     }
@@ -567,22 +586,22 @@
     if (d < 6160) return 5128 + (d - 6152);
     return -1;
 }
-struct TItem { const float* src4; bf16_t* dst; int ld, K; };
+struct TItem { const float* src4; const float* kw; bf16_t* dst; int ld, K; };
 __device__ __forceinline__ TItem p0_item(const Args& A, int it, int lane) {
     constexpr int I_IN = (DM / 64) * (NIN / 32), I_O = (DM / 64) * (DM / 32), I_GU = (DM / 64) * (2 * DFF / 32), I_D = (DFF / 64) * (DM / 32), I_PG = I_O;
     unsigned char* ws = A.ws; const int n4 = 4 * (lane & 7), kr = lane >> 3; TItem t; int r = it;
     if (r < I_IN) { const int nblk = NIN / 32, kb = r / nblk, nb = r % nblk; const int sc = win_src_col(nb * 32 + n4);
-        t.src4 = sc >= 0 ? A.w_in + (size_t)(kb * 64 + kr) * INC + sc : nullptr; t.ld = INC; t.K = DM; t.dst = (bf16_t*)(ws + WS_WIN) + (size_t)(nb * 32) * DM + kb * 64; return t; } r -= I_IN;
-    if (r < I_O) { const int nblk = DM / 32, kb = r / nblk, nb = r % nblk; t.src4 = A.w_out + (size_t)(kb * 64 + kr) * DM + nb * 32 + n4; t.ld = DM; t.K = DM; t.dst = (bf16_t*)(ws + WS_WO) + (size_t)(nb * 32) * DM + kb * 64; return t; } r -= I_O;
+        t.src4 = sc >= 0 ? A.w_in + (size_t)(kb * 64 + kr) * INC + sc : nullptr; t.kw = A.w_norm_mix + kb * 64 + kr; t.ld = INC; t.K = DM; t.dst = (bf16_t*)(ws + WS_WIN) + (size_t)(nb * 32) * DM + kb * 64; return t; } r -= I_IN;
+    if (r < I_O) { const int nblk = DM / 32, kb = r / nblk, nb = r % nblk; t.src4 = A.w_out + (size_t)(kb * 64 + kr) * DM + nb * 32 + n4; t.kw = nullptr; t.ld = DM; t.K = DM; t.dst = (bf16_t*)(ws + WS_WO) + (size_t)(nb * 32) * DM + kb * 64; return t; } r -= I_O;
     if (r < I_GU) { const int nblk = 2 * DFF / 32, kb = r / nblk, nb = r % nblk; const int d = nb * 32, pn = d >> 8, j = d & 255;
-        t.src4 = ((j < 128) ? A.w_gate + 128 * pn + j : A.w_up + 128 * pn + (j - 128)) + (size_t)(kb * 64 + kr) * DFF + n4; t.ld = DFF; t.K = DM; t.dst = (bf16_t*)(ws + WS_WGU) + (size_t)d * DM + kb * 64; return t; } r -= I_GU;
-    if (r < I_D) { const int nblk = DM / 32, kb = r / nblk, nb = r % nblk; t.src4 = A.w_down + (size_t)(kb * 64 + kr) * DM + nb * 32 + n4; t.ld = DM; t.K = DFF; t.dst = (bf16_t*)(ws + WS_WD) + (size_t)(nb * 32) * DFF + kb * 64; return t; } r -= I_D;
-    if (r < I_PG) { const int nblk = DM / 32, kb = r / nblk, nb = r % nblk; t.src4 = A.w_ple_gate + (size_t)(kb * 64 + kr) * DM + nb * 32 + n4; t.ld = DM; t.K = DM; t.dst = (bf16_t*)(ws + WS_WPG) + (size_t)(nb * 32) * DM + kb * 64; return t; } r -= I_PG;
-    { const int nblk = DM / 32, kb = r / nblk, nb = r % nblk; t.src4 = A.w_ple_proj + (size_t)(kb * 64 + kr) * DM + nb * 32 + n4; t.ld = DM; t.K = PLE; t.dst = (bf16_t*)(ws + WS_WPP) + (size_t)(nb * 32) * PLE + kb * 64; return t; }
+        t.src4 = ((j < 128) ? A.w_gate + 128 * pn + j : A.w_up + 128 * pn + (j - 128)) + (size_t)(kb * 64 + kr) * DFF + n4; t.kw = A.w_norm_ffn + kb * 64 + kr; t.ld = DFF; t.K = DM; t.dst = (bf16_t*)(ws + WS_WGU) + (size_t)d * DM + kb * 64; return t; } r -= I_GU;
+    if (r < I_D) { const int nblk = DM / 32, kb = r / nblk, nb = r % nblk; t.src4 = A.w_down + (size_t)(kb * 64 + kr) * DM + nb * 32 + n4; t.kw = nullptr; t.ld = DM; t.K = DFF; t.dst = (bf16_t*)(ws + WS_WD) + (size_t)(nb * 32) * DFF + kb * 64; return t; } r -= I_D;
+    if (r < I_PG) { const int nblk = DM / 32, kb = r / nblk, nb = r % nblk; t.src4 = A.w_ple_gate + (size_t)(kb * 64 + kr) * DM + nb * 32 + n4; t.kw = A.w_norm_ple + kb * 64 + kr; t.ld = DM; t.K = DM; t.dst = (bf16_t*)(ws + WS_WPG) + (size_t)(nb * 32) * DM + kb * 64; return t; } r -= I_PG;
+    { const int nblk = DM / 32, kb = r / nblk, nb = r % nblk; t.src4 = A.w_ple_proj + (size_t)(kb * 64 + kr) * DM + nb * 32 + n4; t.kw = nullptr; t.ld = DM; t.K = PLE; t.dst = (bf16_t*)(ws + WS_WPP) + (size_t)(nb * 32) * PLE + kb * 64; return t; }
 }
 __device__ __forceinline__ void p0_item_load(const TItem& t, f32x4 (&v)[8]) {
 #pragma unroll
-    for (int i = 0; i < 8; ++i) v[i] = t.src4 ? *(const f32x4*)(t.src4 + (size_t)(8 * i) * t.ld) : (f32x4){0.f, 0.f, 0.f, 0.f};
+    for (int i = 0; i < 8; ++i) { v[i] = t.src4 ? *(const f32x4*)(t.src4 + (size_t)(8 * i) * t.ld) : (f32x4){0.f, 0.f, 0.f, 0.f}; if (t.kw) v[i] = v[i] * t.kw[8 * i]; }
 }
 __device__ __forceinline__ void p0_item_store(const TItem& t, const f32x4 (&v)[8], LAS float* scr, int lane) {
     const int n4 = 4 * (lane & 7), kr = lane >> 3;
@@ -611,10 +630,7 @@
                 for (int i = 0; i < 8; ++i) v[i] = w[i]; }
         }
     }
-    bf16_t* XN = (bf16_t*)(ws + WS_R2);
-    f32x4 wv[8];
-#pragma unroll
-    for (int j = 0; j < 8; ++j) wv[j] = ((const f32x4*)A.w_norm_mix)[64 * j + lane];
+    bf16_t* XB = (bf16_t*)(ws + WS_R2); float* ss0 = (float*)(ws + WS_SS) + 3 * MROWS;
     {
         f32x4 v[8];
 #pragma unroll
@@ -624,13 +640,10 @@
             if (more) {
 #pragma unroll
                 for (int j = 0; j < 8; ++j) nv[j] = ((const f32x4*)(A.x + (size_t)(m + NGW) * DM) + lane)[64 * j]; }
-            float s = 0.f;
-#pragma unroll
-            for (int j = 0; j < 8; ++j) s += (v[j].x * v[j].x + v[j].y * v[j].y) + (v[j].z * v[j].z + v[j].w * v[j].w);
-            const float rs = 1.f / sqrtf(wave_sum(s) * (1.f / DM) + EPS);
-            u32x2* o8 = (u32x2*)(XN + (size_t)m * DM) + lane;
-#pragma unroll
-            for (int j = 0; j < 8; ++j) { const f32x4 y = v[j] * rs * wv[j]; u32x2 w; w.x = cvtpk2(y.x, y.y); w.y = cvtpk2(y.z, y.w); o8[64 * j] = w; }
+            float s = 0.f; u32x2* o8 = (u32x2*)(XB + (size_t)m * DM) + lane;
+#pragma unroll
+            for (int j = 0; j < 8; ++j) { s += (v[j].x * v[j].x + v[j].y * v[j].y) + (v[j].z * v[j].z + v[j].w * v[j].w); u32x2 w; w.x = cvtpk2(v[j].x, v[j].y); w.y = cvtpk2(v[j].z, v[j].w); o8[64 * j] = w; }
+            s = wave_sum(s); if (lane == 0) ss0[m] = s;
             if (more) {
 #pragma unroll
                 for (int j = 0; j < 8; ++j) v[j] = nv[j]; }
@@ -805,6 +818,12 @@
 #endif
 #ifndef XSYNC
 #define XSYNC 0
+#endif
+#ifndef REP5
+#define REP5 1
+#endif
+#ifndef REP2A
+#define REP2A 1
 #endif
 #ifndef SKIPMASK
 #define SKIPMASK 0
@@ -843,7 +862,7 @@
     for (int rep = 0; rep < XSYNC; ++rep) GRID_BAR();
     PH(1) for (int rep = 0; rep < REP1; ++rep) { const Args A = ARGS(); unsigned char* ws = A.ws;
         pg8::Gemm g{(const bf16_t*)(ws + WS_R2), (const bf16_t*)(ws + WS_WIN), MROWS, NIN, DM}; pg8::StaticOrder S; S.init(MROWS, NIN, G, bx);
-        pg8::EpiProj E{(bf16_t*)(ws + WS_R1), (float*)(ws + WS_G)};
+        pg8::EpiProj E{(bf16_t*)(ws + WS_R1), (float*)(ws + WS_G), (const float*)(ws + WS_SS) + 3 * MROWS};
         pg8::gemm_phase<pg8::EpiProj, pg8::StaticOrder, true, true>(ldsl, g, S, E);
     }
     PH(10) { const Args A = ARGS(); unsigned char* ws = A.ws; float* SS = (float*)(ws + WS_SS);
@@ -852,9 +871,9 @@
         pg8::gemm_phase<pg8::EpiE, pg8::StaticOrder, true, true>(ldsl, g, S, E);
     }
     GRID_BAR();
-    PH(2) { const Args A = ARGS(); for (int v = bx; v < NB * AH + NB * MH; v += G) { scan_sequence(A, v, (LAS float*)ldsl); __syncthreads(); } }
+    PH(2) for (int rep = 0; rep < REP2A; ++rep) { const Args A = ARGS(); for (int v = bx; v < NB * AH + NB * MH; v += G) { scan_sequence(A, v, (LAS float*)ldsl); __syncthreads(); } }
     PH(2) { const Args A = ARGS(); LANEVARS(); qk_norm_rows(A, gw, NGW, lane); }
-    PH(2) { const Args A = ARGS(); LANEVARS(); mconv_rows<0>(A, gw, NGW, lane); }
+    PH(2) for (int rep = 0; rep < REP2A; ++rep) { const Args A = ARGS(); LANEVARS(); mconv_rows<0>(A, gw, NGW, lane); }
     GRID_BAR();
     PH(2) for (int rep = 0; rep < REP2B; ++rep) { const Args A = ARGS(); LANEVARS(); mconv_rows<1>(A, gw, NGW, lane); }
     GRID_BAR();
@@ -877,10 +896,10 @@
     GRID_BAR();
     PH(4) for (int rep = 0; rep < REP4; ++rep) { const Args A = ARGS(); LANEVARS(); mlstm_out_rows(A, gw, NGW, lane); }
     GRID_BAR();
-    PH(5) { const Args A = ARGS(); unsigned char* ws = A.ws; float* SS = (float*)(ws + WS_SS);
+    PH(5) for (int rep = 0; rep < REP5; ++rep) { const Args A = ARGS(); unsigned char* ws = A.ws; float* SS = (float*)(ws + WS_SS);
         pg8::Gemm g{(const bf16_t*)(ws + WS_R2), (const bf16_t*)(ws + WS_WO), MROWS, DM, DM}; pg8::StaticOrder S; S.init(MROWS, DM, G, bx);
-        pg8::EpiRes E{A.x, A.out, (bf16_t*)(ws + WS_R3), A.w_norm_ffn, SS + MROWS};
-        pg8::gemm_phase<pg8::EpiRes, pg8::StaticOrder, true, true>(ldsl, g, S, E);
+        pg8::EpiRes<false> E{A.x, (bf16_t*)(ws + WS_R3), SS + MROWS, rep == 0};
+        pg8::gemm_phase<pg8::EpiRes<false>, pg8::StaticOrder, true, true>(ldsl, g, S, E);
     }
     GRID_BAR();
     PH(6) for (int rep = 0; rep < REP6; ++rep) { const Args A = ARGS(); unsigned char* ws = A.ws; float* SS = (float*)(ws + WS_SS);
@@ -891,13 +910,13 @@
     GRID_BAR();
     PH(7) { const Args A = ARGS(); unsigned char* ws = A.ws; float* SS = (float*)(ws + WS_SS);
         pg8::Gemm g{(const bf16_t*)(ws + WS_R1), (const bf16_t*)(ws + WS_WD), MROWS, DM, DFF}; pg8::StaticOrder S; S.init(MROWS, DM, G, bx);
-        pg8::EpiRes E{A.out, A.out, (bf16_t*)(ws + WS_R2), A.w_norm_ple, SS + 2 * MROWS};
-        pg8::gemm_phase<pg8::EpiRes, pg8::StaticOrder, true, true>(ldsl, g, S, E);
+        pg8::EpiRes<true> E{(const void*)(ws + WS_R3), (bf16_t*)(ws + WS_R2), SS + 2 * MROWS, 1};
+        pg8::gemm_phase<pg8::EpiRes<true>, pg8::StaticOrder, true, true>(ldsl, g, S, E);
     }
     GRID_BAR();
     PH(8) { const Args A = ARGS(); unsigned char* ws = A.ws; float* SS = (float*)(ws + WS_SS);
         pg8::Gemm g{(const bf16_t*)(ws + WS_R2), (const bf16_t*)(ws + WS_WPG), MROWS, DM, DM}; pg8::StaticOrder S; S.init(MROWS, DM, G, bx);
-        pg8::EpiFinal E{A.out, (const bf16_t*)(ws + WS_ERAW), A.w_ple_post, SS + 2 * MROWS, SS};
+        pg8::EpiFinal E{A.out, (const bf16_t*)(ws + WS_R2), (const bf16_t*)(ws + WS_ERAW), A.w_ple_post, SS + 2 * MROWS, SS};
         pg8::gemm_phase<pg8::EpiFinal, pg8::StaticOrder, true, true>(ldsl, g, S, E);
     }
 }
```

After: 2.137 ms. 1.09x faster.
